# Kernel optimization log

Hardware: AMD Instinct MI355X
Metric: run time of the kernel (lower is better)

## Reference

```python
"""One inference step of a 4-layer hybrid streaming encoder trunk (YOCO-style dual path).

Layers 0..N_A_LAYERS-1: HGRN2 gated linear recurrence with state expansion (mixer A).
Layers N_A_LAYERS..DEPTH-1: forgetting attention (FoX, mixer B) that all read ONE shared
K/V + per-head log-forget stream, projected once from the residual stream after the last
mixer-A layer. Every layer: x += W_out( mixer(RMSNorm(x)) * silu(gate) ); then a
per-layer input embedding is added: x += sigmoid(RMSNorm(x) W_pg) * (p[i] W_pin). Final RMSNorm.

Inputs:
  x_prompt   (BATCH, SEQ, D_MODEL)          first SEQ frames of BATCH new streams
  x_sample   (DEC_BATCH, DEC_SEQ, D_MODEL)  next DEC_SEQ frames of DEC_BATCH running streams
  state_hgrn (N_A_LAYERS, DEC_BATCH, H_A, K_A, V_A)   HGRN2 recurrent state per A layer
  cache_k    (DEC_BATCH, PAST_LEN, H_B, D_HEAD_B)     shared FoX keys of past frames
  cache_v    (DEC_BATCH, PAST_LEN, H_B, D_HEAD_B)     shared FoX values of past frames
  cache_logf (DEC_BATCH, PAST_LEN, H_B)               shared per-row per-head log forget values
  p_prompt   (DEPTH, BATCH, SEQ, D_PLE), p_sample (DEPTH, DEC_BATCH, DEC_SEQ, D_PLE)
  followed by the weights.
Output tuple:
  (y_prompt (BATCH, SEQ, D_MODEL),
   y_sample (DEC_BATCH, DEC_SEQ, D_MODEL),
   state_hgrn_prompt (N_A_LAYERS, BATCH, H_A, K_A, V_A),
   state_hgrn_sample (N_A_LAYERS, DEC_BATCH, H_A, K_A, V_A),
   k_prompt (BATCH, SEQ, H_B, D_HEAD_B), v_prompt (BATCH, SEQ, H_B, D_HEAD_B),
   logf_prompt (BATCH, SEQ, H_B),
   k_sample (DEC_BATCH, DEC_SEQ, H_B, D_HEAD_B), v_sample (DEC_BATCH, DEC_SEQ, H_B, D_HEAD_B),
   logf_sample (DEC_BATCH, DEC_SEQ, H_B))
"""
import jax, jax.numpy as jnp
from jax import lax

D_MODEL = 2048
BATCH = 2
SEQ = 16384
DEPTH = 4
DEC_BATCH = 16
DEC_SEQ = 64
PAST_LEN = 1024

CHUNK = 64
N_A_LAYERS = DEPTH // 2
N_B_LAYERS = DEPTH - N_A_LAYERS
EXPAND = 128
H_A = D_MODEL // EXPAND
K_A = EXPAND
V_A = D_MODEL // H_A
H_B = 16
D_HEAD_B = D_MODEL // H_B
QBLOCK = 128
D_PLE = 256
FORGET_BIAS_INIT = 3.0
EPS = 1e-6


def rmsnorm(x, g):
    xf = x.astype(jnp.float32)
    y = xf * lax.rsqrt(jnp.mean(xf * xf, axis=-1, keepdims=True) + EPS)
    return (y * g.astype(jnp.float32)).astype(x.dtype)


def hgrn2_chunk(S, inp):
    """Exact per-token recurrence S_t = diag(f_t) S_{t-1} + k_t v_t^T, o_t = S_t^T q_t over one block.
    S: (B,H,K,V) f32; q,k,g: (B,H,L,K) with g = log f <= 0; v: (B,H,L,V)."""
    q, k, g, v = inp
    L = q.shape[2]
    G = jnp.cumsum(g, axis=2)
    causal = jnp.tril(jnp.ones((L, L), dtype=bool))
    diff = G[:, :, :, None, :] - G[:, :, None, :, :]
    decay = jnp.exp(jnp.where(causal[:, :, None], diff, -jnp.inf))
    A = jnp.einsum('bhtk,bhsk,bhtsk->bhts', q, k, decay)
    o = jnp.einsum('bhts,bhsv->bhtv', A, v) + jnp.einsum('bhtk,bhkv->bhtv', q * jnp.exp(G), S)
    G_last = G[:, :, -1:, :]
    S_new = jnp.exp(G_last[:, :, 0, :])[..., None] * S + jnp.einsum(
        'bhsk,bhsv->bhkv', k * jnp.exp(G_last - G), v)
    return S_new, o


def hgrn2_layer(x, S0, g_norm, w_in, lb, g_out, w_out):
    B, T, _ = x.shape
    z = rmsnorm(x, g_norm) @ w_in
    q, fl, i, gate = jnp.split(z, 4, axis=-1)
    lbf = lb.astype(jnp.float32)
    f = lbf + (1.0 - lbf) * jax.nn.sigmoid(fl.astype(jnp.float32))
    g = jnp.log(f)
    k = 1.0 - f
    q = jax.nn.silu(q.astype(jnp.float32))
    L = min(CHUNK, T)
    nc = T // L

    def blocks(a, d):
        a = a.astype(jnp.float32).reshape(B, nc, L, H_A, d)
        return jnp.transpose(a, (1, 0, 3, 2, 4))

    S_fin, o = lax.scan(hgrn2_chunk, S0.astype(jnp.float32),
                        (blocks(q, K_A), blocks(k, K_A), blocks(g, K_A), blocks(i, V_A)))
    o = jnp.transpose(o, (1, 0, 3, 2, 4)).reshape(B, T, H_A, V_A)
    o = o * lax.rsqrt(jnp.mean(o * o, axis=-1, keepdims=True) + EPS)
    o = o.reshape(B, T, D_MODEL) * g_out.astype(jnp.float32)
    y = (o * jax.nn.silu(gate.astype(jnp.float32))).astype(x.dtype) @ w_out
    return x + y, S_fin


def shared_kv(x, g_kv, w_kv, b_f):
    B, T, _ = x.shape
    z = rmsnorm(x, g_kv) @ w_kv
    k = z[..., :D_MODEL].reshape(B, T, H_B, D_HEAD_B)
    v = z[..., D_MODEL:2 * D_MODEL].reshape(B, T, H_B, D_HEAD_B)
    logf = jax.nn.log_sigmoid(z[..., 2 * D_MODEL:].astype(jnp.float32) + b_f.astype(jnp.float32))
    return k, v, logf


def fox_attention(q, k_all, v_all, dq, dkT, q_off):
    """q: (B,T,H,Dh); k_all,v_all: (B,Lk,H,Dh); dq: (B,T,H) cumulative log-forget at queries;
    dkT: (B,H,Lk) cumulative log-forget at keys. Per-frame causal."""
    B, T, H, Dh = q.shape
    Lk = k_all.shape[1]
    k_pos = jnp.arange(Lk)
    blk = min(QBLOCK, T)
    nb = T // blk
    qb = jnp.moveaxis(q.reshape(B, nb, blk, H, Dh), 1, 0)
    dqb = jnp.moveaxis(dq.reshape(B, nb, blk, H), 1, 0)
    pos = (q_off + jnp.arange(T)).reshape(nb, blk)
    scale = Dh ** -0.5

    def one_block(args):
        qi, dqi, pi = args
        s = jnp.einsum('bqhd,bkhd->bhqk', qi, k_all, preferred_element_type=jnp.float32) * scale
        s = s + jnp.transpose(dqi, (0, 2, 1))[..., None] - dkT[:, :, None, :]
        mask = k_pos[None, :] <= pi[:, None]
        s = jnp.where(mask, s, -jnp.inf)
        pr = jax.nn.softmax(s, axis=-1)
        return jnp.einsum('bhqk,bkhd->bqhd', pr.astype(v_all.dtype), v_all)

    o = lax.map(one_block, (qb, dqb, pos))
    return jnp.moveaxis(o, 0, 1).reshape(B, T, H, Dh)


def fox_layer(x, k_all, v_all, dq, dkT, q_off, g_norm, w_in, w_out):
    B, T, _ = x.shape
    z = rmsnorm(x, g_norm) @ w_in
    q, gate = jnp.split(z, 2, axis=-1)
    o = fox_attention(q.reshape(B, T, H_B, D_HEAD_B), k_all, v_all, dq, dkT, q_off)
    o = o.reshape(B, T, D_MODEL).astype(jnp.float32) * jax.nn.silu(gate.astype(jnp.float32))
    return x + o.astype(x.dtype) @ w_out


def ple_add(x, p_i, w_pin, g_pg, w_pg):
    e = (p_i @ w_pin).astype(jnp.float32)
    gate = jax.nn.sigmoid((rmsnorm(x, g_pg) @ w_pg).astype(jnp.float32))
    return x + (gate * e).astype(x.dtype)


def trunk(x, p, hgrn_s0, past_k, past_v, past_logf,
          g_norm_a, w_in_a, lb_logits, g_out_a, w_out_a, g_kv, w_kv, b_f,
          g_norm_b, w_in_b, w_out_b, w_ple_in, g_ple, w_ple_gate, g_final):
    lbs = jnp.cumsum(jax.nn.softmax(lb_logits.astype(jnp.float32), axis=0), axis=0)
    lbs = lbs - lbs[:1]
    hgrn_states = []
    for layer in range(DEPTH):
        if layer < N_A_LAYERS:
            x, s = hgrn2_layer(x, hgrn_s0[layer], g_norm_a[layer], w_in_a[layer], lbs[layer],
                               g_out_a[layer], w_out_a[layer])
            hgrn_states.append(s)
        else:
            j = layer - N_A_LAYERS
            x = fox_layer(x, k_all, v_all, dq, dkT, q_off, g_norm_b[j], w_in_b[j], w_out_b[j])
        x = ple_add(x, p[layer], w_ple_in[layer], g_ple[layer], w_ple_gate[layer])
        if layer == N_A_LAYERS - 1:
            k_new, v_new, logf_new = shared_kv(x, g_kv, w_kv, b_f)
            if past_k is None:
                k_all, v_all, logf_all, q_off = k_new, v_new, logf_new, 0
            else:
                k_all = jnp.concatenate([past_k.astype(k_new.dtype), k_new], axis=1)
                v_all = jnp.concatenate([past_v.astype(v_new.dtype), v_new], axis=1)
                logf_all = jnp.concatenate([past_logf.astype(jnp.float32), logf_new], axis=1)
                q_off = past_k.shape[1]
            dcum = jnp.cumsum(logf_all, axis=1)
            dq = dcum[:, q_off:]
            dkT = jnp.transpose(dcum, (0, 2, 1))
    y = rmsnorm(x, g_final)
    return y, jnp.stack(hgrn_states), k_new, v_new, logf_new


def setup_inputs(seed: int = 0) -> dict:
    key = jax.random.key(seed)
    ks = jax.random.split(key, 32)
    f32 = jnp.float32

    def nrm(k, shape, scale):
        return jax.random.normal(k, shape, f32) * scale

    D = D_MODEL
    return {
        "x_prompt": nrm(ks[0], (BATCH, SEQ, D), 1.0),
        "x_sample": nrm(ks[1], (DEC_BATCH, DEC_SEQ, D), 1.0),
        "state_hgrn": nrm(ks[2], (N_A_LAYERS, DEC_BATCH, H_A, K_A, V_A), 0.5),
        "cache_k": nrm(ks[3], (DEC_BATCH, PAST_LEN, H_B, D_HEAD_B), 1.0),
        "cache_v": nrm(ks[4], (DEC_BATCH, PAST_LEN, H_B, D_HEAD_B), 1.0),
        "cache_logf": jax.nn.log_sigmoid(FORGET_BIAS_INIT + nrm(ks[5], (DEC_BATCH, PAST_LEN, H_B), 1.0)),
        "p_prompt": nrm(ks[6], (DEPTH, BATCH, SEQ, D_PLE), 1.0),
        "p_sample": nrm(ks[7], (DEPTH, DEC_BATCH, DEC_SEQ, D_PLE), 1.0),
        "g_norm_a": 1.0 + nrm(ks[8], (N_A_LAYERS, D), 0.01),
        "w_in_a": nrm(ks[9], (N_A_LAYERS, D, 4 * D), D ** -0.5),
        "lb_logits": nrm(ks[10], (N_A_LAYERS, D), 1.0),
        "g_out_a": 1.0 + nrm(ks[11], (N_A_LAYERS, D), 0.01),
        "w_out_a": nrm(ks[12], (N_A_LAYERS, D, D), D ** -0.5),
        "g_kv": 1.0 + nrm(ks[13], (D,), 0.01),
        "w_kv": nrm(ks[14], (D, 2 * D + H_B), D ** -0.5),
        "b_f": FORGET_BIAS_INIT + nrm(ks[15], (H_B,), 0.1),
        "g_norm_b": 1.0 + nrm(ks[16], (N_B_LAYERS, D), 0.01),
        "w_in_b": nrm(ks[17], (N_B_LAYERS, D, 2 * D), D ** -0.5),
        "w_out_b": nrm(ks[18], (N_B_LAYERS, D, D), D ** -0.5),
        "w_ple_in": nrm(ks[19], (DEPTH, D_PLE, D), D_PLE ** -0.5),
        "g_ple": 1.0 + nrm(ks[20], (DEPTH, D), 0.01),
        "w_ple_gate": nrm(ks[21], (DEPTH, D, D), D ** -0.5),
        "g_final": 1.0 + nrm(ks[22], (D,), 0.01),
    }


def reference(x_prompt, x_sample, state_hgrn, cache_k, cache_v, cache_logf, p_prompt, p_sample,
              g_norm_a, w_in_a, lb_logits, g_out_a, w_out_a, g_kv, w_kv, b_f,
              g_norm_b, w_in_b, w_out_b, w_ple_in, g_ple, w_ple_gate, g_final):
    s0_prompt = jnp.zeros((N_A_LAYERS, x_prompt.shape[0], H_A, K_A, V_A), jnp.float32)
    y_prompt, state_hgrn_prompt, k_prompt, v_prompt, logf_prompt = trunk(
        x_prompt, p_prompt, s0_prompt, None, None, None,
        g_norm_a, w_in_a, lb_logits, g_out_a, w_out_a, g_kv, w_kv, b_f,
        g_norm_b, w_in_b, w_out_b, w_ple_in, g_ple, w_ple_gate, g_final)
    y_sample, state_hgrn_sample, k_sample, v_sample, logf_sample = trunk(
        x_sample, p_sample, state_hgrn, cache_k, cache_v, cache_logf,
        g_norm_a, w_in_a, lb_logits, g_out_a, w_out_a, g_kv, w_kv, b_f,
        g_norm_b, w_in_b, w_out_b, w_ple_in, g_ple, w_ple_gate, g_final)
    return (y_prompt, y_sample, state_hgrn_prompt, state_hgrn_sample,
            k_prompt, v_prompt, logf_prompt, k_sample, v_sample, logf_sample)
```

## Files before the change

kernel.hip:

```cpp
#ifndef EMU_HOST
#include <hip/hip_runtime.h>
#endif
#include <cstdio>
#include <cstdint>

constexpr int D = 2048, H = 16, HD = 128, DPLE = 256;
constexpr int NBP = 2, TP = 16384, MP = NBP * TP;
constexpr int NBS = 16, TS = 64, MS = NBS * TS;
constexpr int M = MP + MS;
constexpr int PAST = 1024, LKS = PAST + TS;
constexpr int NSEG = 16, SEGC = 16, CH = 64;
constexpr int NKVQ = 8448;
constexpr float EPS = 1e-6f;
constexpr float LOG2E = 1.4426950408889634f;

constexpr size_t O_YP = 0, O_YS = O_YP + (size_t)MP * D, O_STP = O_YS + (size_t)MS * D, O_STS = O_STP + (size_t)2 * NBP * H * HD * HD,
                 O_KP = O_STS + (size_t)2 * NBS * H * HD * HD, O_VP = O_KP + (size_t)MP * D, O_LFP = O_VP + (size_t)MP * D, O_KS = O_LFP + (size_t)MP * H,
                 O_VS = O_KS + (size_t)MS * D, O_LFS = O_VS + (size_t)MS * D, O_END = O_LFS + (size_t)MS * H;
static_assert(O_END == 217595904ull, "output size");

constexpr size_t MiB = 1u << 20;
constexpr size_t WS_CTL = 0, CTL_ZERO_BYTES = 3 * MiB;
constexpr size_t WS_SS = 1 * MiB;
constexpr size_t WS_LBV = 3 * MiB;
constexpr size_t WS_GSEG = 3 * MiB + 64 * 1024;
constexpr size_t WS_DP = 4 * MiB, WS_DS = 6 * MiB, WS_LF = 8 * MiB;
constexpr size_t WS_WAIN = 12 * MiB, WS_WAOUT = 76 * MiB, WS_WKVQ = 92 * MiB, WS_WBIN1 = 125 * MiB, WS_WBOUT = 141 * MiB, WS_WPIN = 157 * MiB, WS_WPG = 161 * MiB;
constexpr size_t WS_X = 193 * MiB, WS_XB = 457 * MiB, WS_ZQ = 589 * MiB, WS_ZG = 721 * MiB, WS_ZV = 853 * MiB, WS_ZGATE = 985 * MiB, WS_OB = 1117 * MiB, WS_EB = 1249 * MiB;
constexpr size_t WS_PB = 1381 * MiB, WS_KS = 1447 * MiB, WS_VS = 1515 * MiB, WS_LSEG = 1583 * MiB, WS_SSTART = 1615 * MiB, WS_XB2 = 1647 * MiB, WS_END = 1779 * MiB;
constexpr size_t WS_KP = WS_ZG, WS_VP = WS_ZV;
static_assert(WS_SS + 9ull * M * 4 <= CTL_ZERO_BYTES && (size_t)M * D * 2 == 132 * MiB && (size_t)NKVQ * D * 2 <= 33 * MiB && (size_t)NBS * LKS * D * 2 <= 68 * MiB, "ws map");
constexpr int CW_TMO = 0, CW_BAR = 4096, CW_KMAX = 8192;

constexpr int RING_BYTES = 131072, LDSCTL_OFF = RING_BYTES, MISC_OFF = LDSCTL_OFF + 320, LDS_BYTES = 147456, NWAVES = 8;

typedef unsigned short bf16_t;
typedef short bf16x8 __attribute__((ext_vector_type(8)));
typedef float f32x4 __attribute__((ext_vector_type(4)));
typedef float f32x2 __attribute__((ext_vector_type(2)));
typedef unsigned u32x4 __attribute__((ext_vector_type(4)));
typedef unsigned u32x2 __attribute__((ext_vector_type(2)));
typedef _Float16 h16x2 __attribute__((ext_vector_type(2)));

#ifndef EMU_HOST
#define DEV __device__ __forceinline__
#define GAS __attribute__((address_space(1)))
#define LAS __attribute__((address_space(3)))
#define BLOCK_SYNC() __syncthreads()
#define SHFL_XOR(v, m) __shfl_xor((v), (m))
#define MFMA16(a, b, c) __builtin_amdgcn_mfma_f32_16x16x32_bf16((a), (b), (c), 0, 0, 0)
#define ATOMIC_ADD_F32(p, v) ((void)__hip_atomic_fetch_add((p), (v), __ATOMIC_RELAXED, __HIP_MEMORY_SCOPE_AGENT))
#define ATOMIC_MAX_U32(p, v) ((void)__hip_atomic_fetch_max((p), (v), __ATOMIC_RELAXED, __HIP_MEMORY_SCOPE_AGENT))
DEV float fexp(float x) { return __expf(x); }
DEV float fexp2(float x) { return __builtin_amdgcn_exp2f(x); }
DEV float flog(float x) { return __logf(x); }
DEV float frcp(float x) { return __builtin_amdgcn_rcpf(x); }
DEV float frsq(float x) { return __builtin_amdgcn_rsqf(x); }
DEV unsigned pk2(float lo, float hi) { unsigned r; asm volatile("v_cvt_pk_bf16_f32 %0, %1, %2" : "=v"(r) : "v"(lo), "v"(hi)); return r; }
#endif
DEV float bf_lo(unsigned w) { return __builtin_bit_cast(float, w << 16); }
DEV float bf_hi(unsigned w) { return __builtin_bit_cast(float, w & 0xffff0000u); }
DEV float bf2f(bf16_t b) { return __builtin_bit_cast(float, (unsigned)b << 16); }
DEV unsigned pkh2(float lo, float hi) { h16x2 t = {(_Float16)lo, (_Float16)hi}; return __builtin_bit_cast(unsigned, t); }
DEV float h_lo(unsigned w) { h16x2 t = __builtin_bit_cast(h16x2, w); return (float)t.x; }
DEV float h_hi(unsigned w) { h16x2 t = __builtin_bit_cast(h16x2, w); return (float)t.y; }
DEV float sigmoidf_(float z) { return frcp(1.0f + fexp(-z)); }
DEV float siluf_(float z) { return z * frcp(1.0f + fexp(-z)); }

#ifndef EMU_HOST
namespace pg8 {
#define PG8_LAS __attribute__((address_space(3)))
typedef unsigned short bf16_t;
typedef short bf16x8 __attribute__((ext_vector_type(8)));
typedef float f32x4 __attribute__((ext_vector_type(4)));
typedef unsigned u32x4 __attribute__((ext_vector_type(4)));
constexpr int BM = 256, BK = 64, HALF = 128, HTB = HALF * BK * 2  , STAGE_BYTES = 8 * HTB, NXCD = 8, WGM = 8;

__host__ __device__ __forceinline__ int lds_byte(int r, int c) { const int st = (r >> 4) * 2 + (c >> 5), rr = r & 15, cc = c & 31, ob = rr * 64 + cc * 2; return st * 1024 + (ob ^ (((ob >> 9) & 1) << 5)); }
__host__ __device__ __forceinline__ void stage_rc(int b, int& R, int& C) { const int st = b / 1024, sb = b % 1024, swz = sb ^ (((sb >> 9) & 1) << 5); R = (st >> 1) * 16 + swz / 64; C = (st & 1) * 32 + (swz % 64) / 2; }
__host__ __device__ __forceinline__ int perm32(int rho) { const int n = rho >> 4, i = rho & 15; return 8 * (i >> 2) + 4 * n + (i & 3); }

struct Unit { int pm, pn; };
struct Gemm { const bf16_t* A; const bf16_t* Bt; int M, N, K; };

struct StaticOrder {
    int nM, nN, nwg, G, c;
    __host__ __device__ void init(int M, int N, int G_, int c_) { nM = M / BM; nN = N / BM; nwg = nM * nN; G = G_; c = c_; }
    __host__ __device__ bool next(int i, Unit& u) const {
        const long L = (long)i * G + c; if (L >= nwg) return false;
        int wgid = (int)L; { const int q = nwg / NXCD, r = nwg % NXCD, xcd = wgid % NXCD, off = wgid / NXCD; wgid = (xcd < r ? xcd * (q + 1) : r * (q + 1) + (xcd - r) * q) + off; }
        const int nig = WGM * nN, gid = wgid / nig, fm = gid * WGM, gsz = (nM - fm) < WGM ? (nM - fm) : WGM;
        u.pm = fm + ((wgid % nig) % gsz); u.pn = (wgid % nig) / gsz; return true;
    }
    __device__ __forceinline__ void a_ready(const Unit&) const {}
    __device__ __forceinline__ void done(const Unit&) const {}
};

__device__ __forceinline__ unsigned cvt_pk_bf16(float lo, float hi) { unsigned r; asm volatile("v_cvt_pk_bf16_f32 %0, %1, %2" : "=v"(r) : "v"(lo), "v"(hi)); return r; }
typedef float f32x2 __attribute__((ext_vector_type(2)));

struct EpiBf16 {
    static constexpr bool PERM = true, AFTER_DRAIN = false;
    bf16_t* O; int ldc;
    __device__ __forceinline__ void operator()(const f32x4 (&acc)[2][2][4][2], const Unit& u, int wr, int wc, int fr, int fq) const {
        const int row0 = u.pm * BM + wr * 64 + fr, col0 = u.pn * BM + wc * 32 + 8 * fq;
#pragma unroll
        for (int ai = 0; ai < 2; ++ai)
#pragma unroll
            for (int m = 0; m < 4; ++m) { bf16_t* rowp = O + (size_t)(row0 + ai * HALF + m * 16) * ldc + col0;
#pragma unroll
                for (int bj = 0; bj < 2; ++bj) { const f32x4 v0 = acc[ai][bj][m][0], v1 = acc[ai][bj][m][1];
                    u32x4 w; w.x = cvt_pk_bf16(v0[0], v0[1]); w.y = cvt_pk_bf16(v0[2], v0[3]); w.z = cvt_pk_bf16(v1[0], v1[1]); w.w = cvt_pk_bf16(v1[2], v1[3]);
                    *(u32x4*)(rowp + bj * HALF) = w; } }
    }
};

struct EpiAin {
    static constexpr bool PERM = true, AFTER_DRAIN = false;
    const float* ss; const float* lb; bf16_t* zq; bf16_t* zg; bf16_t* zv; bf16_t* zgate;
    template <int TYPE> __device__ __forceinline__ void run(const f32x4 (&acc)[2][2][4][2], const Unit& u, int wr, int wc, int fr, int fq, bf16_t* base) const {
        const int ct = (u.pn & 7) * BM + wc * 32 + 8 * fq, row0 = u.pm * BM + wr * 64 + fr;
#pragma unroll
        for (int ai = 0; ai < 2; ++ai)
#pragma unroll
            for (int m = 0; m < 4; ++m) { const int row = row0 + ai * HALF + m * 16; const float rstd = frsq(ss[row] * (1.0f / D) + EPS);
                bf16_t* rowp = base + (size_t)row * D + ct;
#pragma unroll
                for (int bj = 0; bj < 2; ++bj) { f32x4 v0 = acc[ai][bj][m][0] * rstd, v1 = acc[ai][bj][m][1] * rstd; u32x4 w;
                    if (TYPE == 1) {
                        const f32x4 l0 = *(const f32x4*)(lb + ct + bj * HALF), l1 = *(const f32x4*)(lb + ct + bj * HALF + 4);
#pragma unroll
                        for (int j = 0; j < 4; ++j) { v0[j] = fmaxf(flog(l0[j] + (1.0f - l0[j]) * sigmoidf_(v0[j])), -80.0f); v1[j] = fmaxf(flog(l1[j] + (1.0f - l1[j]) * sigmoidf_(v1[j])), -80.0f); }
                        w.x = pkh2(v0[0], v0[1]); w.y = pkh2(v0[2], v0[3]); w.z = pkh2(v1[0], v1[1]); w.w = pkh2(v1[2], v1[3]);
                    } else {
                        if (TYPE == 0) {
#pragma unroll
                            for (int j = 0; j < 4; ++j) { v0[j] = siluf_(v0[j]); v1[j] = siluf_(v1[j]); } }
                        w.x = cvt_pk_bf16(v0[0], v0[1]); w.y = cvt_pk_bf16(v0[2], v0[3]); w.z = cvt_pk_bf16(v1[0], v1[1]); w.w = cvt_pk_bf16(v1[2], v1[3]);
                    }
                    *(u32x4*)(rowp + bj * HALF) = w; } }
    }
    __device__ __forceinline__ void operator()(const f32x4 (&acc)[2][2][4][2], const Unit& u, int wr, int wc, int fr, int fq) const {
        const int type = u.pn >> 3;
        if (type == 0) run<0>(acc, u, wr, wc, fr, fq, zq); else if (type == 1) run<1>(acc, u, wr, wc, fr, fq, zg); else if (type == 2) run<2>(acc, u, wr, wc, fr, fq, zv); else run<0>(acc, u, wr, wc, fr, fq, zgate);
    }
};

struct EpiBin {
    static constexpr bool PERM = true, AFTER_DRAIN = false;
    const float* ss; int tbase; bf16_t* kp; bf16_t* vp; bf16_t* ks; bf16_t* vs; bf16_t* zq; bf16_t* zgate; float* out; float* lf; const float* bf;
    template <int TYPE> __device__ __forceinline__ void run(const f32x4 (&acc)[2][2][4][2], const Unit& u, int wr, int wc, int fr, int fq) const {
        const int ct = (u.pn & 7) * BM + wc * 32 + 8 * fq, row0 = u.pm * BM + wr * 64 + fr; const bool smp = u.pm >= MP / BM;
#pragma unroll
        for (int ai = 0; ai < 2; ++ai)
#pragma unroll
            for (int m = 0; m < 4; ++m) { const int row = row0 + ai * HALF + m * 16; const float rstd = frsq(ss[row] * (1.0f / D) + EPS);
                const int ms = row - MP;
                if (TYPE == 4) {
                    if (wc == 0 && fq < 2) { const f32x4 v0 = acc[ai][0][m][0] * rstd + *(const f32x4*)(bf + 8 * fq), v1 = acc[ai][0][m][1] * rstd + *(const f32x4*)(bf + 8 * fq + 4); f32x4 r0, r1;
#pragma unroll
                        for (int j = 0; j < 4; ++j) { r0[j] = fminf(v0[j], 0.f) - log1pf(expf(-fabsf(v0[j]))); r1[j] = fminf(v1[j], 0.f) - log1pf(expf(-fabsf(v1[j]))); }
                        float* o = smp ? out + O_LFS + (size_t)ms * H + 8 * fq : out + O_LFP + (size_t)row * H + 8 * fq; float* l = lf + (size_t)row * H + 8 * fq;
                        *(f32x4*)o = r0; *(f32x4*)(o + 4) = r1; *(f32x4*)l = r0; *(f32x4*)(l + 4) = r1; }
                } else {
                    bf16_t* rowp; float* orow = nullptr;
                    if (TYPE == 0 || TYPE == 1) {
                        if (smp) { const size_t kr = (size_t)(ms / TS) * LKS + PAST + (ms % TS); rowp = (TYPE == 0 ? ks : vs) + kr * D + ct; orow = out + (TYPE == 0 ? O_KS : O_VS) + (size_t)ms * D + ct; }
                        else { rowp = (TYPE == 0 ? kp : vp) + (size_t)row * D + ct; orow = out + (TYPE == 0 ? O_KP : O_VP) + (size_t)row * D + ct; }
                    } else rowp = (TYPE == 2 ? zq : zgate) + (size_t)row * D + ct;
#pragma unroll
                    for (int bj = 0; bj < 2; ++bj) { f32x4 v0 = acc[ai][bj][m][0] * rstd, v1 = acc[ai][bj][m][1] * rstd;
                        if (TYPE == 0 || TYPE == 1) { *(f32x4*)(orow + bj * HALF) = v0; *(f32x4*)(orow + bj * HALF + 4) = v1; }
                        if (TYPE == 3) {
#pragma unroll
                            for (int j = 0; j < 4; ++j) { v0[j] = siluf_(v0[j]); v1[j] = siluf_(v1[j]); } }
                        u32x4 w; w.x = cvt_pk_bf16(v0[0], v0[1]); w.y = cvt_pk_bf16(v0[2], v0[3]); w.z = cvt_pk_bf16(v1[0], v1[1]); w.w = cvt_pk_bf16(v1[2], v1[3]);
                        *(u32x4*)(rowp + bj * HALF) = w; }
                } }
    }
    __device__ __forceinline__ void operator()(const f32x4 (&acc)[2][2][4][2], const Unit& u, int wr, int wc, int fr, int fq) const {
        const int type = (u.pn >> 3) + tbase;
        if (type == 0) run<0>(acc, u, wr, wc, fr, fq); else if (type == 1) run<1>(acc, u, wr, wc, fr, fq); else if (type == 2) run<2>(acc, u, wr, wc, fr, fq); else if (type == 3) run<3>(acc, u, wr, wc, fr, fq); else run<4>(acc, u, wr, wc, fr, fq);
    }
};

template <bool PLE> struct EpiRes {
    static constexpr bool PERM = false, AFTER_DRAIN = false;
    const float* xin_p; const float* xin_s; float* xout_p; float* xout_s; bf16_t* xb; float* ss_out; const float* ss_in; const bf16_t* e;
    __device__ __forceinline__ void operator()(const f32x4 (&acc)[2][2][4][2], const Unit& u, int wr, int wc, int fr, int fq) const {
        const int row0 = u.pm * BM + wr * 64 + fr, col0 = u.pn * BM + wc * 32 + 4 * fq; const bool smp = u.pm >= MP / BM;
        const float* xi = smp ? xin_s : xin_p; float* xo = smp ? xout_s : xout_p; const int rsub = smp ? MP : 0;
        float sacc[8];
#pragma unroll
        for (int ai = 0; ai < 2; ++ai)
#pragma unroll
            for (int m = 0; m < 4; ++m) { const int row = row0 + ai * HALF + m * 16; const size_t off = (size_t)row * D + col0, offx = (size_t)(row - rsub) * D + col0;
                float rstd = 1.f; if (PLE) rstd = frsq(ss_in[row] * (1.0f / D) + EPS);
                float s = 0.f;
#pragma unroll
                for (int bj = 0; bj < 2; ++bj)
#pragma unroll
                    for (int n = 0; n < 2; ++n) { const int o = bj * HALF + n * 16; const f32x4 xv = *(const f32x4*)(xi + offx + o); f32x4 a = acc[ai][bj][m][n];
                        if (PLE) { const u32x2 ev = *(const u32x2*)(e + off + o); a = a * rstd;
                            a[0] = sigmoidf_(a[0]) * bf_lo(ev.x); a[1] = sigmoidf_(a[1]) * bf_hi(ev.x); a[2] = sigmoidf_(a[2]) * bf_lo(ev.y); a[3] = sigmoidf_(a[3]) * bf_hi(ev.y); }
                        const f32x4 xn = xv + a; *(f32x4*)(xo + offx + o) = xn;
                        u32x2 w; w.x = cvt_pk_bf16(xn[0], xn[1]); w.y = cvt_pk_bf16(xn[2], xn[3]); *(u32x2*)(xb + off + o) = w;
                        s += (xn[0] * xn[0] + xn[1] * xn[1]) + (xn[2] * xn[2] + xn[3] * xn[3]); }
                s += __shfl_xor(s, 16); s += __shfl_xor(s, 32); sacc[ai * 4 + m] = s; }
#pragma unroll
        for (int j = 0; j < 2; ++j) { const float v = fq == 0 ? sacc[4 * j] : fq == 1 ? sacc[4 * j + 1] : fq == 2 ? sacc[4 * j + 2] : sacc[4 * j + 3];
            __hip_atomic_fetch_add(ss_out + row0 + j * HALF + fq * 16, v, __ATOMIC_RELAXED, __HIP_MEMORY_SCOPE_AGENT); }
    }
};

template <class Epi, class Sched, bool ALIGN_EPI = false, bool SP2 = false>
__device__ __forceinline__ void gemm_phase(PG8_LAS unsigned char* lds, const Gemm g, const Sched& S, const Epi& E, const int wave_in) {
    int tid_; asm volatile("v_mbcnt_lo_u32_b32 %0, -1, 0\n\tv_mbcnt_hi_u32_b32 %0, -1, %0" : "=v"(tid_)); tid_ += wave_in * 64;
    const int tid = tid_, wid = __builtin_amdgcn_readfirstlane(tid >> 6), lane = tid & 63, wr = wid >> 2, wc = wid & 3, fr = lane & 15, fq = lane >> 4;
    const int K = g.K, nt = K / BK;
    unsigned voffA[2], voffB[2];
#pragma unroll
    for (int i = 0; i < 2; ++i) { int R, C; stage_rc(tid * 16 + i * 8192, R, C); const int Rb = Epi::PERM ? ((R & ~31) + perm32(R & 31)) : R;
        voffA[i] = (unsigned)(R * K + C) * 2u; voffB[i] = (unsigned)(Rb * K + C) * 2u; }
    const size_t kstep = (size_t)(BK * 2);
    const size_t hstep = (size_t)HALF * K * 2;
    const size_t tstep = 2 * hstep;
    const unsigned ldsw = (unsigned)wid * 1024u;
    const int aoff = lds_byte(wr * 64 + fr, fq * 8), boff = lds_byte(wc * 32 + fr, fq * 8);
#define PG8_SA(b, h) (((b) * 2 + (h)) * HTB)
#define PG8_SB(b, h) ((4 + (b) * 2 + (h)) * HTB)
#define PG8_STAGE(bufoff, gbase, voff) do { _Pragma("unroll") for (int _i = 0; _i < 2; ++_i) \
        __builtin_amdgcn_global_load_lds((const unsigned*)((const char*)(gbase) + (voff)[_i]), (PG8_LAS unsigned*)(lds + (bufoff) + ldsw + _i * 8192), 16, 0, 0); } while (0)
#define PG8_LDA(dst, b, h) do { _Pragma("unroll") for (int m = 0; m < 4; ++m) _Pragma("unroll") for (int k = 0; k < 2; ++k) dst[m][k] = *(const PG8_LAS bf16x8*)(lds + PG8_SA(b, h) + aoff + m * 2048 + k * 1024); } while (0)
#define PG8_LDB(dst, b, h) do { _Pragma("unroll") for (int n = 0; n < 2; ++n) _Pragma("unroll") for (int k = 0; k < 2; ++k) dst[n][k] = *(const PG8_LAS bf16x8*)(lds + PG8_SB(b, h) + boff + n * 2048 + k * 1024); } while (0)
#define PG8_MMA(ai, bj, At, Bt) do { __builtin_amdgcn_s_setprio(1); _Pragma("unroll") for (int m = 0; m < 4; ++m) _Pragma("unroll") for (int n = 0; n < 2; ++n) _Pragma("unroll") for (int k = 0; k < 2; ++k) \
        acc[ai][bj][m][n] = __builtin_amdgcn_mfma_f32_16x16x32_bf16(Bt[n][k], At[m][k], acc[ai][bj][m][n], 0, 0, 0); __builtin_amdgcn_s_setprio(0); } while (0)
#define PG8_WAIT_V(n) asm volatile("s_waitcnt vmcnt(" #n ")" ::: "memory")
#define PG8_WAIT_L(n) asm volatile("s_waitcnt lgkmcnt(" #n ")" ::: "memory")
#define PG8_BAR __builtin_amdgcn_s_barrier()
#define PG8_SCHED __builtin_amdgcn_sched_barrier(0)
    Unit cur, nxt; int ui = 0;
    if (!S.next(0, cur)) return;
    f32x4 acc[2][2][4][2];
#pragma unroll
    for (int a = 0; a < 2; ++a)
#pragma unroll
        for (int b = 0; b < 2; ++b)
#pragma unroll
            for (int m = 0; m < 4; ++m)
#pragma unroll
                for (int n = 0; n < 2; ++n) acc[a][b][m][n] = (f32x4){0.f, 0.f, 0.f, 0.f};
    bf16x8 At[4][2], B0[2][2], B1[2][2];
    const char* cA = (const char*)g.A + (size_t)cur.pm * tstep; const char* cB = (const char*)g.Bt + (size_t)cur.pn * tstep;
    S.a_ready(cur);
    if constexpr (SP2) {
        PG8_STAGE(PG8_SB(0, 0), cB, voffB); PG8_STAGE(PG8_SB(0, 1), cB + hstep, voffB); PG8_STAGE(PG8_SA(0, 0), cA, voffA); PG8_STAGE(PG8_SA(0, 1), cA + hstep, voffA);
        if (wr == 1) PG8_BAR;
        PG8_WAIT_V(2); PG8_BAR;
        PG8_STAGE(PG8_SB(1, 0), cB + kstep, voffB); PG8_STAGE(PG8_SA(1, 0), cA + kstep, voffA); PG8_STAGE(PG8_SB(1, 1), cB + hstep + kstep, voffB);
        PG8_WAIT_V(6); PG8_BAR;
    } else {
        PG8_STAGE(PG8_SB(0, 0), cB, voffB); PG8_STAGE(PG8_SA(0, 0), cA, voffA); PG8_STAGE(PG8_SB(0, 1), cB + hstep, voffB); PG8_STAGE(PG8_SA(0, 1), cA + hstep, voffA);
        if (wr == 1) PG8_BAR;
        PG8_WAIT_V(4); PG8_BAR;
        PG8_STAGE(PG8_SB(1, 0), cB + kstep, voffB); PG8_STAGE(PG8_SA(1, 0), cA + kstep, voffA); PG8_STAGE(PG8_SB(1, 1), cB + hstep + kstep, voffB);
        PG8_WAIT_V(6); PG8_BAR;
    }
    for (;;) {
        const bool has_next = S.next(ui + 1, nxt);
        const char* nA = has_next ? (const char*)g.A + (size_t)nxt.pm * tstep : cA; const char* nB = has_next ? (const char*)g.Bt + (size_t)nxt.pn * tstep : cB;
        for (int t = 0; t < nt; t += 2) {
            const bool last = (t == nt - 2);
            const char* a1 = cA + (size_t)(t + 1) * kstep;
            const char* a2 = last ? nA : cA + (size_t)(t + 2) * kstep; const char* b2 = last ? nB : cB + (size_t)(t + 2) * kstep;
            const char* a3 = a2 + kstep; const char* b3 = b2 + kstep;
            if (last && has_next) S.a_ready(nxt);
            if constexpr (SP2) {
            PG8_LDB(B0, 0, 0); PG8_LDB(B1, 0, 1); PG8_SCHED; PG8_LDA(At, 0, 0); PG8_STAGE(PG8_SA(1, 1), a1 + hstep, voffA);
            PG8_WAIT_V(8); PG8_WAIT_L(0); PG8_BAR; PG8_MMA(0, 0, At, B0); PG8_MMA(0, 1, At, B1); PG8_BAR; PG8_SCHED;
            PG8_LDA(At, 0, 1); PG8_STAGE(PG8_SB(0, 0), b2, voffB); PG8_STAGE(PG8_SB(0, 1), b2 + hstep, voffB); PG8_STAGE(PG8_SA(0, 0), a2, voffA);
            PG8_WAIT_V(8); PG8_WAIT_L(0); PG8_BAR; PG8_MMA(1, 0, At, B0); PG8_MMA(1, 1, At, B1); PG8_BAR; PG8_SCHED;
            PG8_LDB(B0, 1, 0); PG8_LDB(B1, 1, 1); PG8_SCHED; PG8_LDA(At, 1, 0); PG8_STAGE(PG8_SA(0, 1), a2 + hstep, voffA);
            PG8_WAIT_V(8); PG8_WAIT_L(0); PG8_BAR; PG8_MMA(0, 0, At, B0); PG8_MMA(0, 1, At, B1); PG8_BAR; PG8_SCHED;
            PG8_LDA(At, 1, 1); PG8_STAGE(PG8_SB(1, 0), b3, voffB); PG8_STAGE(PG8_SB(1, 1), b3 + hstep, voffB); PG8_STAGE(PG8_SA(1, 0), a3, voffA);
            PG8_WAIT_V(8); PG8_WAIT_L(0); PG8_BAR; PG8_MMA(1, 0, At, B0); PG8_MMA(1, 1, At, B1); PG8_BAR; PG8_SCHED;
            } else {
            PG8_LDB(B0, 0, 0); PG8_SCHED; PG8_LDA(At, 0, 0); PG8_STAGE(PG8_SA(1, 1), a1 + hstep, voffA);
            PG8_WAIT_L(8); PG8_BAR; PG8_WAIT_L(0); PG8_MMA(0, 0, At, B0); PG8_BAR; PG8_SCHED;
            PG8_LDB(B1, 0, 1); PG8_STAGE(PG8_SB(0, 0), b2, voffB);
            PG8_BAR; PG8_WAIT_L(0); PG8_MMA(0, 1, At, B1); PG8_BAR;
            PG8_LDA(At, 0, 1); PG8_STAGE(PG8_SA(0, 0), a2, voffA);
            PG8_BAR; PG8_WAIT_L(0); PG8_MMA(1, 0, At, B0); PG8_BAR; PG8_SCHED;
            PG8_STAGE(PG8_SB(0, 1), b2 + hstep, voffB);
            PG8_WAIT_V(6); PG8_BAR; PG8_MMA(1, 1, At, B1); PG8_BAR;
            PG8_LDB(B0, 1, 0); PG8_SCHED; PG8_LDA(At, 1, 0); PG8_STAGE(PG8_SA(0, 1), a2 + hstep, voffA);
            PG8_WAIT_L(8); PG8_BAR; PG8_WAIT_L(0); PG8_MMA(0, 0, At, B0); PG8_BAR; PG8_SCHED;
            PG8_LDB(B1, 1, 1); PG8_STAGE(PG8_SB(1, 0), b3, voffB);
            PG8_BAR; PG8_WAIT_L(0); PG8_MMA(0, 1, At, B1); PG8_BAR;
            PG8_LDA(At, 1, 1); PG8_STAGE(PG8_SA(1, 0), a3, voffA);
            PG8_BAR; PG8_WAIT_L(0); PG8_MMA(1, 0, At, B0); PG8_BAR; PG8_SCHED;
            PG8_STAGE(PG8_SB(1, 1), b3 + hstep, voffB);
            PG8_WAIT_V(6); PG8_BAR; PG8_MMA(1, 1, At, B1); PG8_BAR;
            }
        }
        if constexpr (ALIGN_EPI) { if (wr == 0) PG8_BAR; }
        if constexpr (!Epi::AFTER_DRAIN) { E(acc, cur, wr, wc, fr, fq); S.done(cur); }
        if (!has_next) break;
#pragma unroll
        for (int a = 0; a < 2; ++a)
#pragma unroll
            for (int b = 0; b < 2; ++b)
#pragma unroll
                for (int m = 0; m < 4; ++m)
#pragma unroll
                    for (int n = 0; n < 2; ++n) acc[a][b][m][n] = (f32x4){0.f, 0.f, 0.f, 0.f};
        cur = nxt; cA = nA; cB = nB; ++ui;
        if constexpr (ALIGN_EPI) { if (wr == 1) PG8_BAR; }
    }
    PG8_WAIT_V(0);
    if constexpr (!ALIGN_EPI) { if (wr == 0) PG8_BAR; }
    PG8_BAR;
    if constexpr (Epi::AFTER_DRAIN) { E.fused(acc, cur, wr, wc, fr, fq, lds, wid, lane); S.done(cur); }
#undef PG8_SA
#undef PG8_SB
#undef PG8_STAGE
#undef PG8_LDA
#undef PG8_LDB
#undef PG8_MMA
#undef PG8_WAIT_V
#undef PG8_WAIT_L
#undef PG8_BAR
#undef PG8_SCHED
}
}
#endif
#ifndef EMU_HOST
#define SCHED_FENCE() __builtin_amdgcn_sched_barrier(0)
#define OPAQUE(v) asm volatile("" : "+v"(v))
#define UNIFORM(x) __builtin_amdgcn_readfirstlane(x)
#define WAVE_ALL(p) (__all(p) != 0)
#else
#define SCHED_FENCE() do {} while (0)
#define OPAQUE(v) do {} while (0)
#define UNIFORM(x) (x)
#define WAVE_ALL(p) (p)
#endif
constexpr int HG_QM = 0, HG_KM = 17408, HG_KMT = 34816, HG_VT = 53248, HG_A = 71680, HG_VEC = 80896, HG_GSUM = 82432, HG_OSQ = 86528, HG_END = 88576;
static_assert(HG_END <= RING_BYTES, "HGRN LDS");

template <bool FULL>
DEV void hgrn_unit(LAS unsigned char* lds, int tid, const bf16_t* zq, const bf16_t* zg, const bf16_t* zv, const bf16_t* zgate, const float* gout, bf16_t* ob,
                   int rowbase, int nchunks, int h, const float* s_init, float* s_out, float* gseg_out) {
    OPAQUE(tid);
    const int lane = tid & 63, w = UNIFORM(tid >> 6), l16 = lane & 15, q4 = lane >> 4, kp = tid & 63, tg = w;
    f32x4 S[8];
#pragma unroll
    for (int kb = 0; kb < 8; ++kb)
#pragma unroll
        for (int r = 0; r < 4; ++r) S[kb][r] = s_init ? s_init[(size_t)(16 * kb + 4 * q4 + r) * HD + 16 * w + l16] : 0.f;
    unsigned pq[8], pg[8], pv[8];
    const size_t colq = (size_t)h * HD + 2 * kp;
#pragma unroll
    for (int i = 0; i < 8; ++i) { const size_t o = (size_t)(rowbase + 8 * tg + i) * D + colq; pg[i] = *(const unsigned*)(zg + o); pv[i] = *(const unsigned*)(zv + o); if (FULL) pq[i] = *(const unsigned*)(zq + o); }
    float gs0 = 0.f, gs1 = 0.f;
    for (int c = 0; c < nchunks; ++c) {
        float G0[8], G1[8], g0[8], g1[8];
        { float c0 = 0.f, c1 = 0.f;
#pragma unroll
          for (int i = 0; i < 8; ++i) { g0[i] = h_lo(pg[i]); g1[i] = h_hi(pg[i]); c0 += g0[i]; c1 += g1[i]; G0[i] = c0; G1[i] = c1; }
          *(LAS f32x2*)(lds + HG_GSUM + (tg * 128 + 2 * kp) * 4) = (f32x2){c0, c1}; }
        BLOCK_SYNC();
        float P0 = 0.f, P1 = 0.f, T0 = 0.f, T1 = 0.f, M0 = 0.f, M1 = 0.f;
#pragma unroll
        for (int j = 0; j < 8; ++j) { const f32x2 s = *(const LAS f32x2*)(lds + HG_GSUM + (j * 128 + 2 * kp) * 4); if (j < tg) { P0 += s.x; P1 += s.y; } if (j < 4) { M0 += s.x; M1 += s.y; } T0 += s.x; T1 += s.y; }
        unsigned kmw[8];
#pragma unroll
        for (int i = 0; i < 8; ++i) { const int t = 8 * tg + i; const float Gt0 = P0 + G0[i], Gt1 = P1 + G1[i];
            const float ek0 = fexp(fminf(M0 - Gt0, 80.f)), ek1 = fexp(fminf(M1 - Gt1, 80.f));
            kmw[i] = pk2((1.f - fexp(g0[i])) * ek0, (1.f - fexp(g1[i])) * ek1);
            if (FULL) { const float eq0 = fexp(fminf(Gt0 - M0, 80.f)), eq1 = fexp(fminf(Gt1 - M1, 80.f));
                *(LAS unsigned*)(lds + HG_QM + t * 272 + 4 * kp) = pk2(bf_lo(pq[i]) * eq0, bf_hi(pq[i]) * eq1);
                *(LAS unsigned*)(lds + HG_KM + t * 272 + 4 * kp) = kmw[i]; } }
        { u32x4 a, b;
          a.x = (kmw[0] & 0xffffu) | (kmw[1] << 16); a.y = (kmw[2] & 0xffffu) | (kmw[3] << 16); a.z = (kmw[4] & 0xffffu) | (kmw[5] << 16); a.w = (kmw[6] & 0xffffu) | (kmw[7] << 16);
          b.x = (kmw[0] >> 16) | (kmw[1] & 0xffff0000u); b.y = (kmw[2] >> 16) | (kmw[3] & 0xffff0000u); b.z = (kmw[4] >> 16) | (kmw[5] & 0xffff0000u); b.w = (kmw[6] >> 16) | (kmw[7] & 0xffff0000u);
          *(LAS u32x4*)(lds + HG_KMT + (2 * kp) * 144 + tg * 16) = a; *(LAS u32x4*)(lds + HG_KMT + (2 * kp + 1) * 144 + tg * 16) = b;
          a.x = (pv[0] & 0xffffu) | (pv[1] << 16); a.y = (pv[2] & 0xffffu) | (pv[3] << 16); a.z = (pv[4] & 0xffffu) | (pv[5] << 16); a.w = (pv[6] & 0xffffu) | (pv[7] << 16);
          b.x = (pv[0] >> 16) | (pv[1] & 0xffff0000u); b.y = (pv[2] >> 16) | (pv[3] & 0xffff0000u); b.z = (pv[4] >> 16) | (pv[5] & 0xffff0000u); b.w = (pv[6] >> 16) | (pv[7] & 0xffff0000u);
          *(LAS u32x4*)(lds + HG_VT + (2 * kp) * 144 + tg * 16) = a; *(LAS u32x4*)(lds + HG_VT + (2 * kp + 1) * 144 + tg * 16) = b; }
        if (tg == 0) { LAS float* vec = (LAS float*)(lds + HG_VEC);
            *(LAS f32x2*)(vec + 2 * kp) = (f32x2){fexp(M0), fexp(M1)}; *(LAS f32x2*)(vec + 128 + 2 * kp) = (f32x2){fexp(T0), fexp(T1)}; *(LAS f32x2*)(vec + 256 + 2 * kp) = (f32x2){fexp(T0 - M0), fexp(T1 - M1)};
            gs0 += T0; gs1 += T1; }
        if (c + 1 < nchunks) {
#pragma unroll
            for (int i = 0; i < 8; ++i) { const size_t o = (size_t)(rowbase + (c + 1) * CH + 8 * tg + i) * D + colq; pg[i] = *(const unsigned*)(zg + o); pv[i] = *(const unsigned*)(zv + o); if (FULL) pq[i] = *(const unsigned*)(zq + o); } }
        BLOCK_SYNC();
        if (FULL) { const int tb = w & 3;
#pragma unroll
            for (int sbi = 0; sbi < 2; ++sbi) { const int sb = 2 * (w >> 2) + sbi;
                if (sb <= tb) { f32x4 acc = {0.f, 0.f, 0.f, 0.f};
#pragma unroll
                    for (int st = 0; st < 4; ++st) { const bf16x8 a = *(const LAS bf16x8*)(lds + HG_KM + (16 * sb + l16) * 272 + (32 * st + 8 * q4) * 2), b = *(const LAS bf16x8*)(lds + HG_QM + (16 * tb + l16) * 272 + (32 * st + 8 * q4) * 2);
                        acc = MFMA16(a, b, acc); }
                    if (sb == tb) {
#pragma unroll
                        for (int r = 0; r < 4; ++r) if (4 * q4 + r > l16) acc[r] = 0.f; }
                    *(LAS u32x2*)(lds + HG_A + (16 * tb + l16) * 144 + (16 * sb + 4 * q4) * 2) = (u32x2){pk2(acc[0], acc[1]), pk2(acc[2], acc[3])};
                } else if ((sb >> 1) <= (tb >> 1)) *(LAS u32x2*)(lds + HG_A + (16 * tb + l16) * 144 + (16 * sb + 4 * q4) * 2) = (u32x2){0u, 0u};
            }
            BLOCK_SYNC(); }
        const LAS float* vec = (const LAS float*)(lds + HG_VEC);
        bf16x8 vtf[2];
#pragma unroll
        for (int ss = 0; ss < 2; ++ss) vtf[ss] = *(const LAS bf16x8*)(lds + HG_VT + (16 * w + l16) * 144 + (32 * ss + 8 * q4) * 2);
        f32x4 o[4];
        if (FULL) {
            bf16x8 bfr[4];
#pragma unroll
            for (int j = 0; j < 4; ++j) { const f32x4 e0 = *(const LAS f32x4*)(vec + 32 * j + 4 * q4), e1 = *(const LAS f32x4*)(vec + 32 * j + 16 + 4 * q4);
                u32x4 t; t.x = pk2(S[2 * j][0] * e0[0], S[2 * j][1] * e0[1]); t.y = pk2(S[2 * j][2] * e0[2], S[2 * j][3] * e0[3]); t.z = pk2(S[2 * j + 1][0] * e1[0], S[2 * j + 1][1] * e1[1]); t.w = pk2(S[2 * j + 1][2] * e1[2], S[2 * j + 1][3] * e1[3]);
                bfr[j] = __builtin_bit_cast(bf16x8, t); }
#pragma unroll
            for (int tb = 0; tb < 4; ++tb) { f32x4 acc = {0.f, 0.f, 0.f, 0.f};
#pragma unroll
                for (int j = 0; j < 4; ++j) { const u32x2 a0 = *(const LAS u32x2*)(lds + HG_QM + (16 * tb + l16) * 272 + (32 * j + 4 * q4) * 2), a1 = *(const LAS u32x2*)(lds + HG_QM + (16 * tb + l16) * 272 + (32 * j + 16 + 4 * q4) * 2);
                    const u32x4 t = {a0.x, a0.y, a1.x, a1.y}; acc = MFMA16(__builtin_bit_cast(bf16x8, t), bfr[j], acc); }
#pragma unroll
                for (int ss = 0; ss < 2; ++ss) if (ss == 0 || tb >= 2) { const bf16x8 a = *(const LAS bf16x8*)(lds + HG_A + (16 * tb + l16) * 144 + (32 * ss + 8 * q4) * 2); acc = MFMA16(a, vtf[ss], acc); }
                o[tb] = acc; SCHED_FENCE(); }
        }
#pragma unroll
        for (int kb = 0; kb < 8; ++kb) { f32x4 u = {0.f, 0.f, 0.f, 0.f};
#pragma unroll
            for (int ss = 0; ss < 2; ++ss) { const bf16x8 a = *(const LAS bf16x8*)(lds + HG_KMT + (16 * kb + l16) * 144 + (32 * ss + 8 * q4) * 2); u = MFMA16(a, vtf[ss], u); }
            const f32x4 av = *(const LAS f32x4*)(vec + 128 + 16 * kb + 4 * q4), bv = *(const LAS f32x4*)(vec + 256 + 16 * kb + 4 * q4);
#pragma unroll
            for (int r = 0; r < 4; ++r) S[kb][r] = av[r] * S[kb][r] + bv[r] * u[r]; SCHED_FENCE(); }
        if (FULL) {
#pragma unroll
            for (int tb = 0; tb < 4; ++tb)
#pragma unroll
                for (int r = 0; r < 4; ++r) { float sq = o[tb][r] * o[tb][r]; sq += SHFL_XOR(sq, 1); sq += SHFL_XOR(sq, 2); sq += SHFL_XOR(sq, 4); sq += SHFL_XOR(sq, 8);
                    if (l16 == 0) *(LAS float*)(lds + HG_OSQ + ((16 * tb + 4 * q4 + r) * 8 + w) * 4) = sq; }
            BLOCK_SYNC();
            const int col = h * HD + 16 * w + l16; const float gv = gout[col];
#pragma unroll
            for (int tb = 0; tb < 4; ++tb)
#pragma unroll
                for (int r = 0; r < 4; ++r) { const int t = 16 * tb + 4 * q4 + r; const f32x4 s0 = *(const LAS f32x4*)(lds + HG_OSQ + t * 32), s1 = *(const LAS f32x4*)(lds + HG_OSQ + t * 32 + 16);
                    const float tot = ((s0[0] + s0[1]) + (s0[2] + s0[3])) + ((s1[0] + s1[1]) + (s1[2] + s1[3])); const float rstd = frsq(tot * (1.0f / HD) + EPS);
                    const size_t oo = (size_t)(rowbase + c * CH + t) * D + col;
                    ob[oo] = (bf16_t)(pk2(o[tb][r] * rstd * gv * bf2f(zgate[oo]), 0.f) & 0xffffu); }
        }
    }
    if (s_out) {
#pragma unroll
        for (int kb = 0; kb < 8; ++kb)
#pragma unroll
            for (int r = 0; r < 4; ++r) s_out[(size_t)(16 * kb + 4 * q4 + r) * HD + 16 * w + l16] = S[kb][r]; }
    if (gseg_out && tg == 0) { gseg_out[2 * kp] = gs0; gseg_out[2 * kp + 1] = gs1; }
    BLOCK_SYNC();
}

DEV void hgrn_scan(int gtid, int GT, const float* lseg, const float* gseg, float* sstart) {
    OPAQUE(gtid);
    for (int e = gtid; e < 32 * HD * HD; e += GT) { const int stream = e >> 14, kv = e & 16383, k = kv >> 7; float s = 0.f;
        for (int j = 0; j < NSEG - 1; ++j) { const size_t sj = (size_t)stream * NSEG + j; s = fexp(gseg[sj * HD + k]) * s + lseg[(sj << 14) + kv]; sstart[((sj + 1) << 14) + kv] = s; } }
}

template <int PT>
DEV void cumsum_unit(LAS unsigned char* lds, int tid, const float* a, int na, int sa, const float* b, int sb, int n, float* dst) {
    OPAQUE(tid);
    LAS double* part = (LAS double*)lds; LAS double* grp = part + 512;
    float v[PT]; double loc = 0.0;
#pragma unroll
    for (int i = 0; i < PT; ++i) { const int p = tid * PT + i; v[i] = p < n ? (p < na ? a[(size_t)p * sa] : b[(size_t)(p - na) * sb]) : 0.f; loc += (double)v[i]; }
    part[tid] = loc;
    BLOCK_SYNC();
    double pre = 0.0; const int g0 = tid & ~15;
    for (int j = g0; j < tid; ++j) pre += part[j];
    if ((tid & 15) == 15) grp[tid >> 4] = pre + loc;
    BLOCK_SYNC();
    for (int j = 0; j < (tid >> 4); ++j) pre += grp[j];
#pragma unroll
    for (int i = 0; i < PT; ++i) { const int p = tid * PT + i; pre += (double)v[i]; if (p < n) dst[p] = (float)pre; }
    BLOCK_SYNC();
}

DEV void knorm_unit(int tid, const bf16_t* Kb, int nkeys, unsigned* dst) {
    OPAQUE(tid);
    const int sub = tid & 15, kr = tid >> 4; float mx = 0.f;
    for (int k0 = 0; k0 < nkeys; k0 += 32) { const u32x4 t = *(const u32x4*)(Kb + (size_t)(k0 + kr) * D + sub * 8); float s = 0.f;
#pragma unroll
        for (int e = 0; e < 4; ++e) { const float a = bf_lo(t[e]), b = bf_hi(t[e]); s += a * a + b * b; }
        s += SHFL_XOR(s, 1); s += SHFL_XOR(s, 2); s += SHFL_XOR(s, 4); s += SHFL_XOR(s, 8); mx = fmaxf(mx, s); }
    mx = fmaxf(mx, SHFL_XOR(mx, 16)); mx = fmaxf(mx, SHFL_XOR(mx, 32));
    if ((tid & 63) == 0) ATOMIC_MAX_U32(dst, __builtin_bit_cast(unsigned, mx));
}

constexpr int AT_K = 0, AT_VT = 17408, AT_DK = 35840, AT_FLAG = 36096, AT_END = 36160;
constexpr float PRUNE_T2 = 36.0f;
DEV void attn_block(LAS unsigned char* lds, int tid, const bf16_t* Q, const bf16_t* gate, bf16_t* O, const bf16_t* Kb, const bf16_t* Vb, const float* Dc, int qpos0, int nrows, float kmax) {
    OPAQUE(tid);
    const int lane = tid & 63, w = UNIFORM(tid >> 6), l16 = lane & 15, q4 = lane >> 4, dp = tid & 63, kg = w;
    const bool active = 32 * w < nrows;
    const int ntiles = (qpos0 + nrows + 63) >> 6;
    constexpr float C2 = 0.08838834764831845f * LOG2E;
    bf16x8 Qf[2][4]; float Dq2[2], mrun[2], lrun[2], cb[2]; f32x4 Oa[2][8];
#pragma unroll
    for (int qb = 0; qb < 2; ++qb) { const int r = active ? 32 * w + 16 * qb + l16 : 0;
#pragma unroll
        for (int st = 0; st < 4; ++st) Qf[qb][st] = *(const bf16x8*)(Q + (size_t)r * D + 32 * st + 8 * q4);
        Dq2[qb] = Dc[qpos0 + r] * LOG2E; mrun[qb] = -1e30f; lrun[qb] = 0.f;
        { float q2 = 0.f;
#pragma unroll
          for (int st = 0; st < 4; ++st) { const u32x4 t = __builtin_bit_cast(u32x4, Qf[qb][st]);
#pragma unroll
              for (int e = 0; e < 4; ++e) { const float a = bf_lo(t[e]), b = bf_hi(t[e]); q2 += a * a + b * b; } }
          q2 += SHFL_XOR(q2, 16); q2 += SHFL_XOR(q2, 32); cb[qb] = sqrtf(q2) * kmax * C2 + Dq2[qb]; }
#pragma unroll
        for (int db = 0; db < 8; ++db) Oa[qb][db] = (f32x4){0.f, 0.f, 0.f, 0.f}; }
    u32x4 pk_[2]; unsigned pv[8]; float pd = 0.f;
    const int krow = tid >> 4, kc16 = tid & 15;
#define AT_LOAD(j) do { _Pragma("unroll") for (int i = 0; i < 2; ++i) pk_[i] = *(const u32x4*)(Kb + (size_t)(64 * (j) + krow + 32 * i) * D + kc16 * 8); \
        _Pragma("unroll") for (int i = 0; i < 8; ++i) pv[i] = *(const unsigned*)(Vb + (size_t)(64 * (j) + 8 * kg + i) * D + 2 * dp); \
        if (tid < 64) pd = Dc[64 * (j) + tid] * LOG2E; } while (0)
    AT_LOAD(ntiles - 1);
    const int ks_ = kg >> 2, kq = kg & 3, hb = kq >> 1;
    const int vpos0 = (32 * ks_ + 16 * (kq & 1) + 4 * hb) * 2, vpos1 = vpos0 + 16;
    if (tid < 8) *(LAS unsigned*)(lds + AT_FLAG + tid * 4) = 0u;
    for (int j = ntiles - 1; j >= 0; --j) {
        BLOCK_SYNC();
        { const u32x4 f0 = *(const LAS u32x4*)(lds + AT_FLAG), f1 = *(const LAS u32x4*)(lds + AT_FLAG + 16);
          if (UNIFORM((f0.x & f0.y & f0.z & f0.w & f1.x & f1.y & f1.z & f1.w) != 0u)) break; }
#pragma unroll
        for (int i = 0; i < 2; ++i) *(LAS u32x4*)(lds + AT_K + (krow + 32 * i) * 272 + kc16 * 16) = pk_[i];
        { u32x2 a, b;
          a.x = (pv[0] & 0xffffu) | (pv[1] << 16); a.y = (pv[2] & 0xffffu) | (pv[3] << 16); b.x = (pv[4] & 0xffffu) | (pv[5] << 16); b.y = (pv[6] & 0xffffu) | (pv[7] << 16);
          *(LAS u32x2*)(lds + AT_VT + (2 * dp) * 144 + vpos0) = a; *(LAS u32x2*)(lds + AT_VT + (2 * dp) * 144 + vpos1) = b;
          a.x = (pv[0] >> 16) | (pv[1] & 0xffff0000u); a.y = (pv[2] >> 16) | (pv[3] & 0xffff0000u); b.x = (pv[4] >> 16) | (pv[5] & 0xffff0000u); b.y = (pv[6] >> 16) | (pv[7] & 0xffff0000u);
          *(LAS u32x2*)(lds + AT_VT + (2 * dp + 1) * 144 + vpos0) = a; *(LAS u32x2*)(lds + AT_VT + (2 * dp + 1) * 144 + vpos1) = b; }
        if (tid < 64) *(LAS float*)(lds + AT_DK + tid * 4) = pd;
        BLOCK_SYNC();
        if (j > 0) AT_LOAD(j - 1);
        bool done = true;
        if (active && 64 * j <= qpos0 + 32 * w + 31) {
            f32x4 s[2][4];
#pragma unroll
            for (int kb = 0; kb < 4; ++kb) { bf16x8 kf[4];
#pragma unroll
                for (int st = 0; st < 4; ++st) kf[st] = *(const LAS bf16x8*)(lds + AT_K + (16 * kb + l16) * 272 + (32 * st + 8 * q4) * 2);
#pragma unroll
                for (int qb = 0; qb < 2; ++qb) { f32x4 acc = {0.f, 0.f, 0.f, 0.f};
#pragma unroll
                    for (int st = 0; st < 4; ++st) acc = MFMA16(kf[st], Qf[qb][st], acc);
                    s[qb][kb] = acc; } SCHED_FENCE(); }
            const bool need_mask = 64 * j + 63 > qpos0 + 32 * w;
#pragma unroll
            for (int qb = 0; qb < 2; ++qb) { const int qpos = qpos0 + 32 * w + 16 * qb + l16; float mx = -__builtin_inff();
#pragma unroll
                for (int kb = 0; kb < 4; ++kb) { const f32x4 dk = *(const LAS f32x4*)(lds + AT_DK + (16 * kb + 4 * q4) * 4);
#pragma unroll
                    for (int r = 0; r < 4; ++r) { float v = s[qb][kb][r] * C2 + (Dq2[qb] - dk[r]); if (need_mask && 64 * j + 16 * kb + 4 * q4 + r > qpos) v = -__builtin_inff(); s[qb][kb][r] = v; mx = fmaxf(mx, v); } }
                mx = fmaxf(mx, SHFL_XOR(mx, 16)); mx = fmaxf(mx, SHFL_XOR(mx, 32));
                const float mn = fmaxf(mrun[qb], mx), alpha = fexp2(mrun[qb] - mn); mrun[qb] = mn; float ps = 0.f;
#pragma unroll
                for (int kb = 0; kb < 4; ++kb)
#pragma unroll
                    for (int r = 0; r < 4; ++r) { const float p = fexp2(s[qb][kb][r] - mn); s[qb][kb][r] = p; ps += p; }
                lrun[qb] = lrun[qb] * alpha + ps;
#pragma unroll
                for (int db = 0; db < 8; ++db) Oa[qb][db] = Oa[qb][db] * alpha; }
            bf16x8 pf[2][2];
#pragma unroll
            for (int qb = 0; qb < 2; ++qb)
#pragma unroll
                for (int ks = 0; ks < 2; ++ks) { u32x4 t; t.x = pk2(s[qb][2 * ks][0], s[qb][2 * ks][1]); t.y = pk2(s[qb][2 * ks][2], s[qb][2 * ks][3]); t.z = pk2(s[qb][2 * ks + 1][0], s[qb][2 * ks + 1][1]); t.w = pk2(s[qb][2 * ks + 1][2], s[qb][2 * ks + 1][3]);
                    pf[qb][ks] = __builtin_bit_cast(bf16x8, t); }
#pragma unroll
            for (int db = 0; db < 8; ++db)
#pragma unroll
                for (int ks = 0; ks < 2; ++ks) { const bf16x8 a = *(const LAS bf16x8*)(lds + AT_VT + (16 * db + l16) * 144 + (32 * ks + 8 * q4) * 2);
#pragma unroll
                    for (int qb = 0; qb < 2; ++qb) Oa[qb][db] = MFMA16(a, pf[qb][ks], Oa[qb][db]); if (ks == 1) SCHED_FENCE(); }
        }
        if (active) { const float dk0 = *(const LAS float*)(lds + AT_DK);
            done = (cb[0] - dk0 - mrun[0] < -PRUNE_T2) && (cb[1] - dk0 - mrun[1] < -PRUNE_T2); }
        { const bool wdone = WAVE_ALL(done); if (lane == 0) *(LAS unsigned*)(lds + AT_FLAG + w * 4) = wdone ? 1u : 0u; }
    }
#undef AT_LOAD
    if (active) {
#pragma unroll
        for (int qb = 0; qb < 2; ++qb) { float l = lrun[qb]; l += SHFL_XOR(l, 16); l += SHFL_XOR(l, 32); const float inv = 1.0f / l; const size_t ro = (size_t)(32 * w + 16 * qb + l16) * D;
#pragma unroll
            for (int db = 0; db < 8; ++db) { const u32x2 gt = *(const u32x2*)(gate + ro + 16 * db + 4 * q4); const f32x4 ov = Oa[qb][db] * inv;
                *(u32x2*)(O + ro + 16 * db + 4 * q4) = (u32x2){pk2(ov[0] * bf_lo(gt.x), ov[1] * bf_hi(gt.x)), pk2(ov[2] * bf_lo(gt.y), ov[3] * bf_hi(gt.y))}; } }
    }
    BLOCK_SYNC();
}
#ifndef EMU_HOST
#define RLX_AGENT __ATOMIC_RELAXED, __HIP_MEMORY_SCOPE_AGENT
#define LDS_WAIT() asm volatile("s_waitcnt lgkmcnt(0)" ::: "memory")
typedef GAS unsigned gu32;
#define XB_TMO      128
#define XB_XCNT(j)  (256  + 64 * (j))
#define XB_XSUB(j)  (1280 + 64 * (j))
#define XB_XGEN(j)  (2304 + 64 * (j))
#define XB_TOP      3328
#define XB_TOPGEN   3392
#define XCD_BAR_WORDS 3456
#define XB_SPIN_CAP (1u << 18)

__device__ __forceinline__ unsigned xb_ld(unsigned* p)              { return __hip_atomic_load(p, __ATOMIC_RELAXED, __HIP_MEMORY_SCOPE_AGENT); }
__device__ __forceinline__ unsigned xb_add(unsigned* p, unsigned v) { return __hip_atomic_fetch_add(p, v, __ATOMIC_RELAXED, __HIP_MEMORY_SCOPE_AGENT); }
__device__ __forceinline__ unsigned xb_xcc_id() { return (unsigned)__builtin_amdgcn_s_getreg((3 << 11) | 20) & 0xFu; }
#define XB_SPIN(cond, bar) do { unsigned _sp = 0; while (cond) { __builtin_amdgcn_s_sleep(1); \
    if ((++_sp & 255u) == 0u) { if (xb_ld(&(bar)[XB_TMO])) break; if (_sp > XB_SPIN_CAP) { atomicAdd(&(bar)[XB_TMO], 1u); break; } } } } while (0)

struct XcdBarrier {
    unsigned* bar; unsigned x;
    volatile LAS unsigned* st;
};

__device__ __forceinline__ XcdBarrier xcd_barrier_post(unsigned* bar, volatile LAS unsigned* st) {
    XcdBarrier b; b.bar = bar; b.x = xb_xcc_id(); b.st = st;
    if (threadIdx.x == 0) (void)xb_add(&bar[XB_XCNT(b.x)], 1u);
    return b;
}
__device__ __forceinline__ void xcd_barrier_complete(unsigned* bar, unsigned x, unsigned& nloc, unsigned& nx) {
    const unsigned G = gridDim.x * gridDim.y * gridDim.z;
    unsigned sum, cnt, mine, sp = 0u;
    for (;;) {
        sum = 0u; cnt = 0u; mine = 0u;
#pragma unroll
        for (unsigned j = 0; j < 16; ++j) { const unsigned c = xb_ld(&bar[XB_XCNT(j)]); sum += c; cnt += (c > 0u) ? 1u : 0u; mine = (j == x) ? c : mine; }
        if (sum == G) break;
        __builtin_amdgcn_s_sleep(1);
        if ((++sp & 255u) == 0u) { if (xb_ld(&bar[XB_TMO])) break; if (sp > XB_SPIN_CAP) { atomicAdd(&bar[XB_TMO], 1u); break; } }
    }
    nloc = mine > 0u ? mine : 1u; nx = cnt > 0u ? cnt : 1u;
}

__device__ __forceinline__ void xcd_barrier(const XcdBarrier& b) {
    asm volatile("s_waitcnt vmcnt(0)" ::: "memory");
    __syncthreads();
    if (threadIdx.x == 0) {
        unsigned* bar = b.bar;
        __builtin_amdgcn_s_waitcnt(0);
        unsigned nloc = b.st[0], nx = b.st[1];
        if (nloc == 0u) { xcd_barrier_complete(bar, b.x, nloc, nx); b.st[0] = nloc; b.st[1] = nx; }
        const unsigned old = xb_add(&bar[XB_XSUB(b.x)], 1u);
        const unsigned gen = old / nloc;
        if (old + 1u == (gen + 1u) * nloc) {
            __builtin_amdgcn_fence(__ATOMIC_RELEASE, "agent");
            asm volatile("s_waitcnt vmcnt(0)" ::: "memory");
            const unsigned og = xb_add(&bar[XB_TOP], 1u);
            const unsigned tg = og / nx;
            if (og + 1u == (tg + 1u) * nx) xb_add(&bar[XB_TOPGEN], 1u);
            else XB_SPIN(xb_ld(&bar[XB_TOPGEN]) == tg, bar);
            __builtin_amdgcn_fence(__ATOMIC_ACQUIRE, "agent");
            xb_add(&bar[XB_XGEN(b.x)], 1u);
            asm volatile("s_waitcnt vmcnt(0)" ::: "memory");
        } else {
            XB_SPIN(xb_ld(&bar[XB_XGEN(b.x)]) == gen, bar);
            __builtin_amdgcn_fence(__ATOMIC_ACQUIRE, "agent");
            asm volatile("s_waitcnt vmcnt(0)" ::: "memory");
        }
    }
    __syncthreads();
}


__device__ __forceinline__ void p0_transpose_item(const float* W, int K, int N, int pitch, const float* gain, bf16_t* WT, int row_off, LAS float* scr, int item, int lane) {
    const int nblk = N / 32, kb = item / nblk, nb = item % nblk, k0 = 64 * kb, n0 = 32 * nb;
#pragma unroll 8
    for (int i = 0; i < 32; ++i) { const int kk = 2 * i + (lane >> 5); const float gk = gain ? gain[k0 + kk] : 1.0f; scr[kk * 33 + (lane & 31)] = W[(size_t)(k0 + kk) * pitch + n0 + (lane & 31)] * gk; }
    LDS_WAIT(); asm volatile("" ::: "memory");
    const int c = lane & 7;
#pragma unroll
    for (int j = 0; j < 4; ++j) { const int n = (lane >> 3) + 8 * j; const LAS float* s = scr + (8 * c) * 33 + n;
        u32x4 o; o.x = pk2(s[0 * 33], s[1 * 33]); o.y = pk2(s[2 * 33], s[3 * 33]); o.z = pk2(s[4 * 33], s[5 * 33]); o.w = pk2(s[6 * 33], s[7 * 33]);
        *(u32x4*)(WT + (size_t)(row_off + n0 + n) * K + k0 + 8 * c) = o; }
    LDS_WAIT(); asm volatile("" ::: "memory");
}
__device__ __forceinline__ float wave_sum(float v) {
#pragma unroll
    for (int o = 1; o < 64; o <<= 1) v += __shfl_xor(v, o);
    return v;
}

#ifndef SITES
#define SITES 0xFFFF
#endif
#define SITE(k) ((SITES >> (k)) & 1)
struct Args { const float* in[23]; float* out; unsigned char* ws; int ph_lo, ph_hi; };
constexpr int N_PHASES = 26;
__host__ __device__ constexpr bool phase_nonempty(int p) { return !(p == 15 || p == 20 || p == 21); }

__global__ void __launch_bounds__(NWAVES * 64, 2) fwd(Args args) {
    extern __shared__ __attribute__((aligned(16))) unsigned char lds_raw[];
    LAS unsigned char* lds = (LAS unsigned char*)lds_raw;
    volatile LAS unsigned* MISC = (volatile LAS unsigned*)(lds + MISC_OFF);
    const int wave0 = __builtin_amdgcn_readfirstlane(threadIdx.x >> 6);
    const int G = gridDim.x, bx = blockIdx.x, vcu = (G % 8 == 0) ? (bx % 8) * (G / 8) + bx / 8 : bx;
    gu32* ctl = (gu32*)(args.ws + WS_CTL);
    for (int u = threadIdx.x; u < (LDS_BYTES - LDSCTL_OFF) / 4; u += NWAVES * 64) ((LAS unsigned*)(lds + LDSCTL_OFF))[u] = 0u;
    __syncthreads();
    const bool one_launch = (args.ph_lo == 0 && args.ph_hi == N_PHASES);
    XcdBarrier bar; bar.bar = (unsigned*)(ctl + CW_BAR); bar.x = 0; bar.st = nullptr;
    if (one_launch) bar = xcd_barrier_post((unsigned*)(ctl + CW_BAR), MISC + 8);
    const int lo = args.ph_lo, hi = args.ph_hi;
#define IN(k) (lo <= (k) && (k) < hi)
#define SEAM(k) do { if ((k) + 1 < hi) xcd_barrier(bar); } while (0)
#define SITE_FRAME() int tid; asm volatile("v_mbcnt_lo_u32_b32 %0, -1, 0\n\tv_mbcnt_hi_u32_b32 %0, -1, %0" : "=v"(tid)); tid += wave0 * 64; GAS unsigned char* wsb = (GAS unsigned char*)args.ws; asm volatile("" : "+s"(wsb)); \
    const int lane = tid & 63, wave = wave0, gw = vcu * NWAVES + wave, NGW = G * NWAVES, gtid = vcu * (NWAVES * 64) + tid, GT = G * NWAVES * 64; \
    (void)lane; (void)wave; (void)gw; (void)NGW; (void)gtid; (void)GT; (void)wsb
#define x_prompt (args.in[0])
#define x_sample (args.in[1])
#define state_hgrn (args.in[2])
#define cache_k (args.in[3])
#define cache_v (args.in[4])
#define cache_logf (args.in[5])
#define p_prompt (args.in[6])
#define p_sample (args.in[7])
#define g_norm_a (args.in[8])
#define w_in_a (args.in[9])
#define lb_logits (args.in[10])
#define g_out_a (args.in[11])
#define w_out_a (args.in[12])
#define g_kv (args.in[13])
#define w_kv (args.in[14])
#define b_f (args.in[15])
#define g_norm_b (args.in[16])
#define w_in_b (args.in[17])
#define w_out_b (args.in[18])
#define w_ple_in (args.in[19])
#define g_ple (args.in[20])
#define w_ple_gate (args.in[21])
#define g_final (args.in[22])
#define ss ((float*)(wsb + WS_SS))
#define lbv ((float*)(wsb + WS_LBV))
#define gseg ((float*)(wsb + WS_GSEG))
#define Dp ((float*)(wsb + WS_DP))
#define Ds ((float*)(wsb + WS_DS))
#define LF ((float*)(wsb + WS_LF))
#define W_AIN ((bf16_t*)(wsb + WS_WAIN))
#define W_AOUT ((bf16_t*)(wsb + WS_WAOUT))
#define W_KVQ ((bf16_t*)(wsb + WS_WKVQ))
#define W_BIN1 ((bf16_t*)(wsb + WS_WBIN1))
#define W_BOUT ((bf16_t*)(wsb + WS_WBOUT))
#define W_PIN ((bf16_t*)(wsb + WS_WPIN))
#define W_PG ((bf16_t*)(wsb + WS_WPG))
#define X ((float*)(wsb + WS_X))
#define XB ((bf16_t*)(wsb + WS_XB))
#define XB2 ((bf16_t*)(wsb + WS_XB2))
#define ZQ ((bf16_t*)(wsb + WS_ZQ))
#define ZG ((bf16_t*)(wsb + WS_ZG))
#define ZV ((bf16_t*)(wsb + WS_ZV))
#define ZGATE ((bf16_t*)(wsb + WS_ZGATE))
#define OB ((bf16_t*)(wsb + WS_OB))
#define EB ((bf16_t*)(wsb + WS_EB))
#define PB ((bf16_t*)(wsb + WS_PB))
#define KS ((bf16_t*)(wsb + WS_KS))
#define VS ((bf16_t*)(wsb + WS_VS))
#define KP ((bf16_t*)(wsb + WS_KP))
#define VP ((bf16_t*)(wsb + WS_VP))
#define LSEG ((float*)(wsb + WS_LSEG))
#define SSTART ((float*)(wsb + WS_SSTART))
#define out (args.out)
    if (SITE(10) && IN(0)) { SITE_FRAME();
        LAS float* scr = (LAS float*)(lds + wave * 16384);
        constexpr int I_AIN = 32 * 256, I_SQ = 32 * 64, I_KV = 32 * 128, I_PIN = 4 * 64;
        constexpr int NITEMS = 2 * I_AIN + 2 * I_SQ + 3 * I_KV + 2 * I_SQ + 4 * I_PIN + 4 * I_SQ;
        for (int it = gw; it < NITEMS; it += NGW) {
            int r = it;
            if (r < 2 * I_AIN) { const int l = r / I_AIN; p0_transpose_item(w_in_a + (size_t)l * D * 4 * D, D, 4 * D, 4 * D, g_norm_a + l * D, W_AIN + (size_t)l * 4 * D * D, 0, scr, r % I_AIN, lane); continue; } r -= 2 * I_AIN;
            if (r < 2 * I_SQ) { const int l = r / I_SQ; p0_transpose_item(w_out_a + (size_t)l * D * D, D, D, D, nullptr, W_AOUT + (size_t)l * D * D, 0, scr, r % I_SQ, lane); continue; } r -= 2 * I_SQ;
            if (r < I_KV) { p0_transpose_item(w_kv, D, 2 * D, 2 * D + H, g_kv, W_KVQ, 0, scr, r, lane); continue; } r -= I_KV;
            if (r < I_KV) { p0_transpose_item(w_in_b, D, 2 * D, 2 * D, g_norm_b, W_KVQ, 2 * D, scr, r, lane); continue; } r -= I_KV;
            if (r < I_KV) { p0_transpose_item(w_in_b + (size_t)D * 2 * D, D, 2 * D, 2 * D, g_norm_b + D, W_BIN1, 0, scr, r, lane); continue; } r -= I_KV;
            if (r < 2 * I_SQ) { const int l = r / I_SQ; p0_transpose_item(w_out_b + (size_t)l * D * D, D, D, D, nullptr, W_BOUT + (size_t)l * D * D, 0, scr, r % I_SQ, lane); continue; } r -= 2 * I_SQ;
            if (r < 4 * I_PIN) { const int l = r / I_PIN; p0_transpose_item(w_ple_in + (size_t)l * DPLE * D, DPLE, D, D, nullptr, W_PIN + (size_t)l * D * DPLE, 0, scr, r % I_PIN, lane); continue; } r -= 4 * I_PIN;
            { const int l = r / I_SQ; p0_transpose_item(w_ple_gate + (size_t)l * D * D, D, D, D, g_ple + l * D, W_PG + (size_t)l * D * D, 0, scr, r % I_SQ, lane); }
        }
        for (int e = gtid; e < 256 * D; e += GT) { const int n = e / D, k = e % D; W_KVQ[(size_t)(4 * D + n) * D + k] = n < H ? (bf16_t)(pk2(g_kv[k] * w_kv[(size_t)k * (2 * D + H) + 2 * D + n], 0.f) & 0xffffu) : (bf16_t)0; }
        for (int m = gw; m < M; m += NGW) { const float* xr = m < MP ? x_prompt + (size_t)m * D : x_sample + (size_t)(m - MP) * D; float s = 0.f;
#pragma unroll
            for (int j = 0; j < 8; ++j) { const f32x4 v = *(const f32x4*)(xr + 256 * j + 4 * lane); s += (v[0] * v[0] + v[1] * v[1]) + (v[2] * v[2] + v[3] * v[3]);
                *(u32x2*)(XB + (size_t)m * D + 256 * j + 4 * lane) = (u32x2){pk2(v[0], v[1]), pk2(v[2], v[3])}; }
            s = wave_sum(s); if (lane == 0) ss[m] = s; }
        for (size_t e = (size_t)gtid * 8; e < (size_t)4 * M * DPLE; e += (size_t)GT * 8) { const int l = (int)(e / ((size_t)M * DPLE)); const size_t r = e % ((size_t)M * DPLE); const int m = (int)(r / DPLE), c = (int)(r % DPLE);
            const float* src = m < MP ? p_prompt + ((size_t)l * MP + m) * DPLE + c : p_sample + ((size_t)l * MS + (m - MP)) * DPLE + c;
            const f32x4 a = *(const f32x4*)src, b = *(const f32x4*)(src + 4); *(u32x4*)(PB + e) = (u32x4){pk2(a[0], a[1]), pk2(a[2], a[3]), pk2(b[0], b[1]), pk2(b[2], b[3])}; }
        for (size_t e = (size_t)gtid * 8; e < (size_t)NBS * PAST * D; e += (size_t)GT * 8) { const size_t r = e / D; const int c = (int)(e % D); const size_t b = r / PAST, pos = r % PAST; const size_t d = (b * LKS + pos) * D + c;
            { const f32x4 a = *(const f32x4*)(cache_k + e), bb = *(const f32x4*)(cache_k + e + 4); *(u32x4*)(KS + d) = (u32x4){pk2(a[0], a[1]), pk2(a[2], a[3]), pk2(bb[0], bb[1]), pk2(bb[2], bb[3])}; }
            { const f32x4 a = *(const f32x4*)(cache_v + e), bb = *(const f32x4*)(cache_v + e + 4); *(u32x4*)(VS + d) = (u32x4){pk2(a[0], a[1]), pk2(a[2], a[3]), pk2(bb[0], bb[1]), pk2(bb[2], bb[3])}; } }
        for (int c = gtid; c < D; c += GT) { lbv[c] = 0.f; lbv[D + c] = 1.0f / (1.0f + expf(lb_logits[c] - lb_logits[D + c])); }
        SEAM(0);
    }

#pragma unroll 1
    for (int L = 0; L < 4; ++L) {
        const int pb = 1 + 6 * L; const bool isA = L < 2; const int j = L - 2;
        if (IN(pb)) { SITE_FRAME();
            if (SITE(0) && isA) { pg8::Gemm g{XB, W_AIN + (size_t)L * 4 * D * D, M, 4 * D, D}; pg8::StaticOrder S; S.init(M, 4 * D, G, bx);
                pg8::EpiAin E{ss + (size_t)(2 * L) * M, lbv + L * D, ZQ, ZG, ZV, ZGATE};
                pg8::gemm_phase<pg8::EpiAin, pg8::StaticOrder, true, true>(lds, g, S, E, wave0);
            } else if (SITE(1) && !isA) { const int N = (j == 0) ? NKVQ : 2 * D; pg8::Gemm g{XB, j == 0 ? W_KVQ : W_BIN1, M, N, D}; pg8::StaticOrder S; S.init(M, N, G, bx);
                pg8::EpiBin E{ss + (size_t)(2 * L) * M, j == 0 ? 0 : 2, KP, VP, KS, VS, ZQ, ZGATE, out, LF, b_f};
                pg8::gemm_phase<pg8::EpiBin, pg8::StaticOrder, true, true>(lds, g, S, E, wave0); }
            if (SITE(2)) { int kple = DPLE; asm volatile("" : "+s"(kple));
              pg8::Gemm g{PB + (size_t)L * M * DPLE, W_PIN + (size_t)L * D * DPLE, M, D, kple}; pg8::StaticOrder S; S.init(M, D, G, bx);
              pg8::EpiBf16 E{EB, D};
              pg8::gemm_phase<pg8::EpiBf16, pg8::StaticOrder, true, true>(lds, g, S, E, wave0); }
            SEAM(pb);
        }
        if (IN(pb + 1) && phase_nonempty(pb + 1)) { SITE_FRAME();
            if (SITE(3) && isA) {
                for (int u = vcu; u < 32 * (NSEG - 1); u += G) { const int stream = u / (NSEG - 1), seg = u % (NSEG - 1), b = stream >> 4, h = stream & 15;
                    hgrn_unit<false>(lds, tid, nullptr, ZG, ZV, nullptr, nullptr, nullptr, b * TP + seg * (SEGC * CH), SEGC, h, nullptr, LSEG + ((size_t)(stream * NSEG + seg) << 14), gseg + (size_t)(stream * NSEG + seg) * HD); }
            } else if (SITE(4) && !isA) {
                for (int u = vcu; u < 512 + 256; u += G) {
                    if (u < 512) { const int bh = u >> 4, c = u & 15, b = bh >> 4, h = bh & 15; knorm_unit(tid, KP + ((size_t)b * TP + c * 1024) * D + h * HD, 1024, (unsigned*)(wsb + WS_CTL) + CW_KMAX + bh); }
                    else { const int v = u - 512, b = v >> 4, h = v & 15; knorm_unit(tid, KS + (size_t)b * LKS * D + h * HD, LKS, (unsigned*)(wsb + WS_CTL) + CW_KMAX + 32 + v); } }
                for (int u = vcu; u < 32 + 256; u += G) {
                    if (u < 32) { const int b = u >> 4, h = u & 15; cumsum_unit<32>(lds, tid, LF + (size_t)b * TP * H + h, TP, H, nullptr, 0, TP, Dp + (size_t)u * TP); }
                    else { const int v = u - 32, b = v >> 4, h = v & 15; cumsum_unit<3>(lds, tid, cache_logf + (size_t)b * PAST * H + h, PAST, H, LF + (size_t)(MP + b * TS) * H + h, H, LKS, Ds + (size_t)v * LKS); } }
            }
            SEAM(pb + 1);
        }
        if (SITE(5) && IN(pb + 2) && phase_nonempty(pb + 2)) { SITE_FRAME(); hgrn_scan(gtid, GT, LSEG, gseg, SSTART); SEAM(pb + 2); }
        if (IN(pb + 3)) { SITE_FRAME();
            if (SITE(6) && isA) {
                for (int u = vcu; u < 32 * NSEG + NBS * H; u += G) {
                    if (u < 32 * NSEG) { const int stream = u / NSEG, seg = u % NSEG, b = stream >> 4, h = stream & 15;
                        hgrn_unit<true>(lds, tid, ZQ, ZG, ZV, ZGATE, g_out_a + L * D, OB, b * TP + seg * (SEGC * CH), SEGC, h, seg ? SSTART + ((size_t)(stream * NSEG + seg) << 14) : nullptr,
                                        seg == NSEG - 1 ? out + O_STP + ((size_t)(L * NBP * H + stream) << 14) : nullptr, nullptr); }
                    else { const int v = u - 32 * NSEG, b = v >> 4, h = v & 15;
                        hgrn_unit<true>(lds, tid, ZQ, ZG, ZV, ZGATE, g_out_a + L * D, OB, MP + b * TS, 1, h, state_hgrn + ((size_t)(L * NBS * H + v) << 14), out + O_STS + ((size_t)(L * NBS * H + v) << 14), nullptr); } }
            } else if (SITE(7) && !isA) {
                const float* kmx = (const float*)(wsb + WS_CTL) + CW_KMAX;
                for (int u = vcu; u < 2048 + 256; u += G) {
                    if (u < 2048) { const int bh = u >> 6, qb = u & 63, b = bh >> 4, h = bh & 15; const size_t co = (size_t)h * HD, r0 = (size_t)b * TP + 256 * qb;
                        attn_block(lds, tid, ZQ + r0 * D + co, ZGATE + r0 * D + co, OB + r0 * D + co, KP + (size_t)b * TP * D + co, VP + (size_t)b * TP * D + co, Dp + (size_t)bh * TP, 256 * qb, 256, sqrtf(kmx[bh])); }
                    else { const int v = u - 2048, b = v >> 4, h = v & 15; const size_t co = (size_t)h * HD, r0 = (size_t)MP + b * TS;
                        attn_block(lds, tid, ZQ + r0 * D + co, ZGATE + r0 * D + co, OB + r0 * D + co, KS + (size_t)b * LKS * D + co, VS + (size_t)b * LKS * D + co, Ds + (size_t)v * LKS, PAST, TS, sqrtf(kmx[32 + v])); } }
            }
            SEAM(pb + 3);
        }
        if (SITE(8) && IN(pb + 4)) { SITE_FRAME(); pg8::Gemm g{OB, (isA ? W_AOUT + (size_t)L * D * D : W_BOUT + (size_t)j * D * D), M, D, D}; pg8::StaticOrder S; S.init(M, D, G, bx);
            pg8::EpiRes<false> E{L == 0 ? x_prompt : X, L == 0 ? x_sample : X + (size_t)MP * D, X, X + (size_t)MP * D, XB2, ss + (size_t)(2 * L + 1) * M, nullptr, nullptr};
            pg8::gemm_phase<pg8::EpiRes<false>, pg8::StaticOrder, true, true>(lds, g, S, E, wave0);
            SEAM(pb + 4); }
        if (SITE(9) && IN(pb + 5)) { SITE_FRAME(); pg8::Gemm g{XB2, W_PG + (size_t)L * D * D, M, D, D}; pg8::StaticOrder S; S.init(M, D, G, bx);
            pg8::EpiRes<true> E{X, X + (size_t)MP * D, L == 3 ? out + O_YP : X, L == 3 ? out + O_YS : X + (size_t)MP * D, XB, ss + (size_t)(2 * L + 2) * M, ss + (size_t)(2 * L + 1) * M, EB};
            pg8::gemm_phase<pg8::EpiRes<true>, pg8::StaticOrder, true, true>(lds, g, S, E, wave0);
            SEAM(pb + 5); }
    }
    if (SITE(11) && IN(25)) { SITE_FRAME();
        const float* s8 = ss + (size_t)8 * M;
        for (int m = gw; m < M; m += NGW) { float* yr = out + O_YP + (size_t)m * D; const float rstd = frsq(s8[m] * (1.0f / D) + EPS);
#pragma unroll
            for (int jj = 0; jj < 8; ++jj) { const int c = 256 * jj + 4 * lane; const f32x4 v = *(const f32x4*)(yr + c), gv = *(const f32x4*)(g_final + c); *(f32x4*)(yr + c) = v * rstd * gv; } }
    }
#undef IN
#undef SEAM
}
#undef x_prompt
#undef x_sample
#undef state_hgrn
#undef cache_k
#undef cache_v
#undef cache_logf
#undef p_prompt
#undef p_sample
#undef g_norm_a
#undef w_in_a
#undef lb_logits
#undef g_out_a
#undef w_out_a
#undef g_kv
#undef w_kv
#undef b_f
#undef g_norm_b
#undef w_in_b
#undef w_out_b
#undef w_ple_in
#undef g_ple
#undef w_ple_gate
#undef g_final
#undef ss
#undef lbv
#undef gseg
#undef Dp
#undef Ds
#undef LF
#undef W_AIN
#undef W_AOUT
#undef W_KVQ
#undef W_BIN1
#undef W_BOUT
#undef W_PIN
#undef W_PG
#undef X
#undef XB
#undef XB2
#undef ZQ
#undef ZG
#undef ZV
#undef ZGATE
#undef OB
#undef EB
#undef PB
#undef KS
#undef VS
#undef KP
#undef VP
#undef LSEG
#undef SSTART
#undef out

extern "C" void kernel_launch(void* const* d_in, const int* in_sizes, int n_in, void* d_out, int out_size, void* d_ws, size_t ws_size, hipStream_t stream) {
    static int grid = 0;
    if (grid == 0) {
        if (n_in != 23 || (size_t)out_size != O_END || ws_size < WS_END) { fprintf(stderr, "kernel_launch: unexpected shapes (n_in %d, out %d, ws %zu); nothing launched\n", n_in, out_size, ws_size); grid = -1; return; }
        int dev = 0, cus = 0, per_cu = 0;
        if (hipGetDevice(&dev) != hipSuccess || hipDeviceGetAttribute(&cus, hipDeviceAttributeMultiprocessorCount, dev) != hipSuccess) { grid = -1; return; }
        if (hipFuncSetAttribute((const void*)fwd, hipFuncAttributeMaxDynamicSharedMemorySize, LDS_BYTES) != hipSuccess) { fprintf(stderr, "kernel_launch: hipFuncSetAttribute failed\n"); grid = -1; return; }
        if (hipOccupancyMaxActiveBlocksPerMultiprocessor(&per_cu, (const void*)fwd, NWAVES * 64, LDS_BYTES) != hipSuccess || per_cu < 1) { fprintf(stderr, "kernel_launch: occupancy query says %d\n", per_cu); }
        (void)hipGetLastError();
        grid = cus;
    }
    if (grid < 0) return;
    (void)hipMemsetAsync((char*)d_ws + WS_CTL, 0, CTL_ZERO_BYTES, stream);
    Args a{};
    for (int i = 0; i < 23; ++i) a.in[i] = (const float*)d_in[i];
    a.out = (float*)d_out; a.ws = (unsigned char*)d_ws;
#ifndef MK_PER_PHASE
    a.ph_lo = 0; a.ph_hi = N_PHASES;
    hipLaunchKernelGGL(fwd, dim3(grid), dim3(NWAVES * 64), LDS_BYTES, stream, a);
#else
    for (int p = 0; p < N_PHASES; ++p) { if (!phase_nonempty(p)) continue; a.ph_lo = p; a.ph_hi = p + 1; hipLaunchKernelGGL(fwd, dim3(grid), dim3(NWAVES * 64), LDS_BYTES, stream, a); }
#endif
}
#endif
```

Measured before the change: 10.11 ms.

## Preload residual into accumulators, coalesce HGRN output stores, batch epilogue loads

The residual GEMM epilogue now seeds the accumulators with the input residual in a new init hook instead of loading and adding it after the k-loop. The PLE epilogue batches its x and embedding loads per pair of rows, and the rstd sums are loaded up front in several epilogues. The HGRN output path stages normalized rows through LDS so it can write 16-byte coalesced stores, with the gate prefetched, instead of scattered 2-byte stores. The attention epilogue prefetches its gate values before computing. Repetition probes (NREP) are added but default to one pass, and the earlier residual load adds register pressure during the main loop.

Result: faster. 9.793 ms (-3.1%).

```diff
diff --git a/kernel.hip b/kernel.hip
--- a/kernel.hip
+++ b/kernel.hip
@@ -99,9 +99,20 @@
 __device__ __forceinline__ unsigned cvt_pk_bf16(float lo, float hi) { unsigned r; asm volatile("v_cvt_pk_bf16_f32 %0, %1, %2" : "=v"(r) : "v"(lo), "v"(hi)); return r; }
 typedef float f32x2 __attribute__((ext_vector_type(2)));
 
+__device__ __forceinline__ void zero_acc(f32x4 (&acc)[2][2][4][2]) {
+#pragma unroll
+    for (int a = 0; a < 2; ++a)
+#pragma unroll
+        for (int b = 0; b < 2; ++b)
+#pragma unroll
+            for (int m = 0; m < 4; ++m)
+#pragma unroll
+                for (int n = 0; n < 2; ++n) acc[a][b][m][n] = (f32x4){0.f, 0.f, 0.f, 0.f};
+}
 struct EpiBf16 {
     static constexpr bool PERM = true, AFTER_DRAIN = false;
     bf16_t* O; int ldc;
+    __device__ __forceinline__ void init(f32x4 (&acc)[2][2][4][2], const Unit&, int, int, int, int) const { zero_acc(acc); }
     __device__ __forceinline__ void operator()(const f32x4 (&acc)[2][2][4][2], const Unit& u, int wr, int wc, int fr, int fq) const {
         const int row0 = u.pm * BM + wr * 64 + fr, col0 = u.pn * BM + wc * 32 + 8 * fq;
 #pragma unroll
@@ -118,12 +129,16 @@
 struct EpiAin {
     static constexpr bool PERM = true, AFTER_DRAIN = false;
     const float* ss; const float* lb; bf16_t* zq; bf16_t* zg; bf16_t* zv; bf16_t* zgate;
+    __device__ __forceinline__ void init(f32x4 (&acc)[2][2][4][2], const Unit&, int, int, int, int) const { zero_acc(acc); }
     template <int TYPE> __device__ __forceinline__ void run(const f32x4 (&acc)[2][2][4][2], const Unit& u, int wr, int wc, int fr, int fq, bf16_t* base) const {
         const int ct = (u.pn & 7) * BM + wc * 32 + 8 * fq, row0 = u.pm * BM + wr * 64 + fr;
+        float rs[8];
+#pragma unroll
+        for (int i = 0; i < 8; ++i) rs[i] = ss[row0 + (i >> 2) * HALF + (i & 3) * 16];
 #pragma unroll
         for (int ai = 0; ai < 2; ++ai)
 #pragma unroll
-            for (int m = 0; m < 4; ++m) { const int row = row0 + ai * HALF + m * 16; const float rstd = frsq(ss[row] * (1.0f / D) + EPS);
+            for (int m = 0; m < 4; ++m) { const int row = row0 + ai * HALF + m * 16; const float rstd = frsq(rs[ai * 4 + m] * (1.0f / D) + EPS);
                 bf16_t* rowp = base + (size_t)row * D + ct;
 #pragma unroll
                 for (int bj = 0; bj < 2; ++bj) { f32x4 v0 = acc[ai][bj][m][0] * rstd, v1 = acc[ai][bj][m][1] * rstd; u32x4 w;
@@ -149,12 +164,16 @@
 struct EpiBin {
     static constexpr bool PERM = true, AFTER_DRAIN = false;
     const float* ss; int tbase; bf16_t* kp; bf16_t* vp; bf16_t* ks; bf16_t* vs; bf16_t* zq; bf16_t* zgate; float* out; float* lf; const float* bf;
+    __device__ __forceinline__ void init(f32x4 (&acc)[2][2][4][2], const Unit&, int, int, int, int) const { zero_acc(acc); }
     template <int TYPE> __device__ __forceinline__ void run(const f32x4 (&acc)[2][2][4][2], const Unit& u, int wr, int wc, int fr, int fq) const {
         const int ct = (u.pn & 7) * BM + wc * 32 + 8 * fq, row0 = u.pm * BM + wr * 64 + fr; const bool smp = u.pm >= MP / BM;
+        float rs[8];
+#pragma unroll
+        for (int i = 0; i < 8; ++i) rs[i] = ss[row0 + (i >> 2) * HALF + (i & 3) * 16];
 #pragma unroll
         for (int ai = 0; ai < 2; ++ai)
 #pragma unroll
-            for (int m = 0; m < 4; ++m) { const int row = row0 + ai * HALF + m * 16; const float rstd = frsq(ss[row] * (1.0f / D) + EPS);
+            for (int m = 0; m < 4; ++m) { const int row = row0 + ai * HALF + m * 16; const float rstd = frsq(rs[ai * 4 + m] * (1.0f / D) + EPS);
                 const int ms = row - MP;
                 if (TYPE == 4) {
                     if (wc == 0 && fq < 2) { const f32x4 v0 = acc[ai][0][m][0] * rstd + *(const f32x4*)(bf + 8 * fq), v1 = acc[ai][0][m][1] * rstd + *(const f32x4*)(bf + 8 * fq + 4); f32x4 r0, r1;
@@ -187,26 +206,51 @@
 template <bool PLE> struct EpiRes {
     static constexpr bool PERM = false, AFTER_DRAIN = false;
     const float* xin_p; const float* xin_s; float* xout_p; float* xout_s; bf16_t* xb; float* ss_out; const float* ss_in; const bf16_t* e;
+    __device__ __forceinline__ void init(f32x4 (&acc)[2][2][4][2], const Unit& u, int wr, int wc, int fr, int fq) const {
+        if (PLE) { zero_acc(acc); return; }
+        const int row0 = u.pm * BM + wr * 64 + fr, col0 = u.pn * BM + wc * 32 + 4 * fq; const bool smp = u.pm >= MP / BM;
+        const float* xi = (smp ? xin_s : xin_p) + (size_t)(row0 - (smp ? MP : 0)) * D + col0;
+#pragma unroll
+        for (int ai = 0; ai < 2; ++ai)
+#pragma unroll
+            for (int m = 0; m < 4; ++m)
+#pragma unroll
+                for (int bj = 0; bj < 2; ++bj)
+#pragma unroll
+                    for (int n = 0; n < 2; ++n) acc[ai][bj][m][n] = *(const f32x4*)(xi + (size_t)(ai * HALF + m * 16) * D + bj * HALF + n * 16);
+    }
     __device__ __forceinline__ void operator()(const f32x4 (&acc)[2][2][4][2], const Unit& u, int wr, int wc, int fr, int fq) const {
         const int row0 = u.pm * BM + wr * 64 + fr, col0 = u.pn * BM + wc * 32 + 4 * fq; const bool smp = u.pm >= MP / BM;
-        const float* xi = smp ? xin_s : xin_p; float* xo = smp ? xout_s : xout_p; const int rsub = smp ? MP : 0;
-        float sacc[8];
+        const float* xi = (smp ? xin_s : xin_p) + (size_t)(row0 - (smp ? MP : 0)) * D + col0; float* xo = (smp ? xout_s : xout_p) + (size_t)(row0 - (smp ? MP : 0)) * D + col0;
+        bf16_t* xbp = xb + (size_t)row0 * D + col0; const bf16_t* ep = e + (size_t)row0 * D + col0;
+        float sacc[8], rs[8];
+        if (PLE) {
+#pragma unroll
+            for (int i = 0; i < 8; ++i) rs[i] = ss_in[row0 + (i >> 2) * HALF + (i & 3) * 16]; }
 #pragma unroll
         for (int ai = 0; ai < 2; ++ai)
 #pragma unroll
-            for (int m = 0; m < 4; ++m) { const int row = row0 + ai * HALF + m * 16; const size_t off = (size_t)row * D + col0, offx = (size_t)(row - rsub) * D + col0;
-                float rstd = 1.f; if (PLE) rstd = frsq(ss_in[row] * (1.0f / D) + EPS);
-                float s = 0.f;
-#pragma unroll
-                for (int bj = 0; bj < 2; ++bj)
-#pragma unroll
-                    for (int n = 0; n < 2; ++n) { const int o = bj * HALF + n * 16; const f32x4 xv = *(const f32x4*)(xi + offx + o); f32x4 a = acc[ai][bj][m][n];
-                        if (PLE) { const u32x2 ev = *(const u32x2*)(e + off + o); a = a * rstd;
-                            a[0] = sigmoidf_(a[0]) * bf_lo(ev.x); a[1] = sigmoidf_(a[1]) * bf_hi(ev.x); a[2] = sigmoidf_(a[2]) * bf_lo(ev.y); a[3] = sigmoidf_(a[3]) * bf_hi(ev.y); }
-                        const f32x4 xn = xv + a; *(f32x4*)(xo + offx + o) = xn;
-                        u32x2 w; w.x = cvt_pk_bf16(xn[0], xn[1]); w.y = cvt_pk_bf16(xn[2], xn[3]); *(u32x2*)(xb + off + o) = w;
-                        s += (xn[0] * xn[0] + xn[1] * xn[1]) + (xn[2] * xn[2] + xn[3] * xn[3]); }
-                s += __shfl_xor(s, 16); s += __shfl_xor(s, 32); sacc[ai * 4 + m] = s; }
+            for (int mp = 0; mp < 2; ++mp) {
+                f32x4 xv[2][2][2]; u32x2 ev[2][2][2];
+                if (PLE) {
+#pragma unroll
+                    for (int mm = 0; mm < 2; ++mm)
+#pragma unroll
+                        for (int bj = 0; bj < 2; ++bj)
+#pragma unroll
+                            for (int n = 0; n < 2; ++n) { const size_t o = (size_t)(ai * HALF + (2 * mp + mm) * 16) * D + bj * HALF + n * 16; xv[mm][bj][n] = *(const f32x4*)(xi + o); ev[mm][bj][n] = *(const u32x2*)(ep + o); } }
+#pragma unroll
+                for (int mm = 0; mm < 2; ++mm) { const int m = 2 * mp + mm; float rstd = 1.f; if (PLE) rstd = frsq(rs[ai * 4 + m] * (1.0f / D) + EPS); float s = 0.f;
+#pragma unroll
+                    for (int bj = 0; bj < 2; ++bj)
+#pragma unroll
+                        for (int n = 0; n < 2; ++n) { const size_t o = (size_t)(ai * HALF + m * 16) * D + bj * HALF + n * 16; f32x4 xn = acc[ai][bj][m][n];
+                            if (PLE) { const f32x4 a = xn * rstd; const u32x2 w = ev[mm][bj][n];
+                                xn[0] = xv[mm][bj][n][0] + sigmoidf_(a[0]) * bf_lo(w.x); xn[1] = xv[mm][bj][n][1] + sigmoidf_(a[1]) * bf_hi(w.x); xn[2] = xv[mm][bj][n][2] + sigmoidf_(a[2]) * bf_lo(w.y); xn[3] = xv[mm][bj][n][3] + sigmoidf_(a[3]) * bf_hi(w.y); }
+                            *(f32x4*)(xo + o) = xn;
+                            u32x2 wb; wb.x = cvt_pk_bf16(xn[0], xn[1]); wb.y = cvt_pk_bf16(xn[2], xn[3]); *(u32x2*)(xbp + o) = wb;
+                            s += (xn[0] * xn[0] + xn[1] * xn[1]) + (xn[2] * xn[2] + xn[3] * xn[3]); }
+                    s += __shfl_xor(s, 16); s += __shfl_xor(s, 32); sacc[ai * 4 + m] = s; } }
 #pragma unroll
         for (int j = 0; j < 2; ++j) { const float v = fq == 0 ? sacc[4 * j] : fq == 1 ? sacc[4 * j + 1] : fq == 2 ? sacc[4 * j + 2] : sacc[4 * j + 3];
             __hip_atomic_fetch_add(ss_out + row0 + j * HALF + fq * 16, v, __ATOMIC_RELAXED, __HIP_MEMORY_SCOPE_AGENT); }
@@ -242,14 +286,7 @@
     Unit cur, nxt; int ui = 0;
     if (!S.next(0, cur)) return;
     f32x4 acc[2][2][4][2];
-#pragma unroll
-    for (int a = 0; a < 2; ++a)
-#pragma unroll
-        for (int b = 0; b < 2; ++b)
-#pragma unroll
-            for (int m = 0; m < 4; ++m)
-#pragma unroll
-                for (int n = 0; n < 2; ++n) acc[a][b][m][n] = (f32x4){0.f, 0.f, 0.f, 0.f};
+    E.init(acc, cur, wr, wc, fr, fq);
     bf16x8 At[4][2], B0[2][2], B1[2][2];
     const char* cA = (const char*)g.A + (size_t)cur.pm * tstep; const char* cB = (const char*)g.Bt + (size_t)cur.pn * tstep;
     S.a_ready(cur);
@@ -306,14 +343,7 @@
         if constexpr (ALIGN_EPI) { if (wr == 0) PG8_BAR; }
         if constexpr (!Epi::AFTER_DRAIN) { E(acc, cur, wr, wc, fr, fq); S.done(cur); }
         if (!has_next) break;
-#pragma unroll
-        for (int a = 0; a < 2; ++a)
-#pragma unroll
-            for (int b = 0; b < 2; ++b)
-#pragma unroll
-                for (int m = 0; m < 4; ++m)
-#pragma unroll
-                    for (int n = 0; n < 2; ++n) acc[a][b][m][n] = (f32x4){0.f, 0.f, 0.f, 0.f};
+        E.init(acc, nxt, wr, wc, fr, fq);
         cur = nxt; cA = nA; cB = nB; ++ui;
         if constexpr (ALIGN_EPI) { if (wr == 1) PG8_BAR; }
     }
@@ -354,12 +384,14 @@
     OPAQUE(tid);
     const int lane = tid & 63, w = UNIFORM(tid >> 6), l16 = lane & 15, q4 = lane >> 4, kp = tid & 63, tg = w;
     f32x4 S[8];
-#pragma unroll
-    for (int kb = 0; kb < 8; ++kb)
-#pragma unroll
-        for (int r = 0; r < 4; ++r) S[kb][r] = s_init ? s_init[(size_t)(16 * kb + 4 * q4 + r) * HD + 16 * w + l16] : 0.f;
+    { int so = (4 * q4) * HD + 16 * w + l16;
+#pragma unroll
+      for (int kb = 0; kb < 8; ++kb) {
+#pragma unroll
+        for (int r = 0; r < 4; ++r) S[kb][r] = s_init ? s_init[so + r * HD] : 0.f;
+        so += 16 * HD; OPAQUE(so); } }
     unsigned pq[8], pg[8], pv[8];
-    const size_t colq = (size_t)h * HD + 2 * kp;
+    const size_t colq = (size_t)h * HD + 2 * kp, colo = (size_t)h * HD + 16 * (tid & 7);
 #pragma unroll
     for (int i = 0; i < 8; ++i) { const size_t o = (size_t)(rowbase + 8 * tg + i) * D + colq; pg[i] = *(const unsigned*)(zg + o); pv[i] = *(const unsigned*)(zv + o); if (FULL) pq[i] = *(const unsigned*)(zq + o); }
     float gs0 = 0.f, gs1 = 0.f;
@@ -393,8 +425,11 @@
             gs0 += T0; gs1 += T1; }
         if (c + 1 < nchunks) {
 #pragma unroll
-            for (int i = 0; i < 8; ++i) { const size_t o = (size_t)(rowbase + (c + 1) * CH + 8 * tg + i) * D + colq; pg[i] = *(const unsigned*)(zg + o); pv[i] = *(const unsigned*)(zv + o); if (FULL) pq[i] = *(const unsigned*)(zq + o); } }
+            for (int i = 0; i < 8; ++i) { const size_t o = (size_t)(rowbase + (c + 1) * CH + 8 * tg + i) * D + colq; pg[i] = *(const unsigned*)(zg + o); pv[i] = *(const unsigned*)(zv + o); if (FULL) pq[i] = *(const unsigned*)(zq + o); }
+        }
         BLOCK_SYNC();
+        u32x4 cgt[2];
+        if (FULL) { const bf16_t* gp = zgate + (size_t)(rowbase + c * CH + (tid >> 3)) * D + colo; cgt[0] = *(const u32x4*)gp; cgt[1] = *(const u32x4*)(gp + 8); }
         if (FULL) { const int tb = w & 3;
 #pragma unroll
             for (int sbi = 0; sbi < 2; ++sbi) { const int sb = 2 * (w >> 2) + sbi;
@@ -443,21 +478,28 @@
                 for (int r = 0; r < 4; ++r) { float sq = o[tb][r] * o[tb][r]; sq += SHFL_XOR(sq, 1); sq += SHFL_XOR(sq, 2); sq += SHFL_XOR(sq, 4); sq += SHFL_XOR(sq, 8);
                     if (l16 == 0) *(LAS float*)(lds + HG_OSQ + ((16 * tb + 4 * q4 + r) * 8 + w) * 4) = sq; }
             BLOCK_SYNC();
-            const int col = h * HD + 16 * w + l16; const float gv = gout[col];
-#pragma unroll
-            for (int tb = 0; tb < 4; ++tb)
+            { const float gv = gout[h * HD + 16 * w + l16];
+#pragma unroll
+              for (int tb = 0; tb < 4; ++tb)
 #pragma unroll
                 for (int r = 0; r < 4; ++r) { const int t = 16 * tb + 4 * q4 + r; const f32x4 s0 = *(const LAS f32x4*)(lds + HG_OSQ + t * 32), s1 = *(const LAS f32x4*)(lds + HG_OSQ + t * 32 + 16);
-                    const float tot = ((s0[0] + s0[1]) + (s0[2] + s0[3])) + ((s1[0] + s1[1]) + (s1[2] + s1[3])); const float rstd = frsq(tot * (1.0f / HD) + EPS);
-                    const size_t oo = (size_t)(rowbase + c * CH + t) * D + col;
-                    ob[oo] = (bf16_t)(pk2(o[tb][r] * rstd * gv * bf2f(zgate[oo]), 0.f) & 0xffffu); }
-        }
-    }
-    if (s_out) {
-#pragma unroll
-        for (int kb = 0; kb < 8; ++kb)
-#pragma unroll
-            for (int r = 0; r < 4; ++r) s_out[(size_t)(16 * kb + 4 * q4 + r) * HD + 16 * w + l16] = S[kb][r]; }
+                    const float tot = ((s0[0] + s0[1]) + (s0[2] + s0[3])) + ((s1[0] + s1[1]) + (s1[2] + s1[3]));
+                    *(LAS float*)(lds + HG_QM + (t * 132 + 16 * w + l16) * 4) = o[tb][r] * frsq(tot * (1.0f / HD) + EPS) * gv; } }
+            BLOCK_SYNC();
+            { const int t = tid >> 3, c0 = 16 * (tid & 7); const LAS float* src = (const LAS float*)(lds + HG_QM) + t * 132 + c0;
+              const f32x4 a0 = *(const LAS f32x4*)src, a1 = *(const LAS f32x4*)(src + 4), a2 = *(const LAS f32x4*)(src + 8), a3 = *(const LAS f32x4*)(src + 12);
+              u32x4 w0, w1;
+              w0.x = pk2(a0[0] * bf_lo(cgt[0].x), a0[1] * bf_hi(cgt[0].x)); w0.y = pk2(a0[2] * bf_lo(cgt[0].y), a0[3] * bf_hi(cgt[0].y)); w0.z = pk2(a1[0] * bf_lo(cgt[0].z), a1[1] * bf_hi(cgt[0].z)); w0.w = pk2(a1[2] * bf_lo(cgt[0].w), a1[3] * bf_hi(cgt[0].w));
+              w1.x = pk2(a2[0] * bf_lo(cgt[1].x), a2[1] * bf_hi(cgt[1].x)); w1.y = pk2(a2[2] * bf_lo(cgt[1].y), a2[3] * bf_hi(cgt[1].y)); w1.z = pk2(a3[0] * bf_lo(cgt[1].z), a3[1] * bf_hi(cgt[1].z)); w1.w = pk2(a3[2] * bf_lo(cgt[1].w), a3[3] * bf_hi(cgt[1].w));
+              bf16_t* op = ob + (size_t)(rowbase + c * CH + t) * D + colo; *(u32x4*)op = w0; *(u32x4*)(op + 8) = w1; }
+        }
+    }
+    if (s_out) { int so = (4 * q4) * HD + 16 * w + l16; OPAQUE(so);
+#pragma unroll
+        for (int kb = 0; kb < 8; ++kb) {
+#pragma unroll
+            for (int r = 0; r < 4; ++r) s_out[so + r * HD] = S[kb][r];
+            so += 16 * HD; OPAQUE(so); } }
     if (gseg_out && tg == 0) { gseg_out[2 * kp] = gs0; gseg_out[2 * kp + 1] = gs1; }
     BLOCK_SYNC();
 }
@@ -592,9 +634,12 @@
     if (active) {
 #pragma unroll
         for (int qb = 0; qb < 2; ++qb) { float l = lrun[qb]; l += SHFL_XOR(l, 16); l += SHFL_XOR(l, 32); const float inv = 1.0f / l; const size_t ro = (size_t)(32 * w + 16 * qb + l16) * D;
-#pragma unroll
-            for (int db = 0; db < 8; ++db) { const u32x2 gt = *(const u32x2*)(gate + ro + 16 * db + 4 * q4); const f32x4 ov = Oa[qb][db] * inv;
-                *(u32x2*)(O + ro + 16 * db + 4 * q4) = (u32x2){pk2(ov[0] * bf_lo(gt.x), ov[1] * bf_hi(gt.x)), pk2(ov[2] * bf_lo(gt.y), ov[3] * bf_hi(gt.y))}; } }
+            u32x2 gt[8];
+#pragma unroll
+            for (int db = 0; db < 8; ++db) gt[db] = *(const u32x2*)(gate + ro + 16 * db + 4 * q4);
+#pragma unroll
+            for (int db = 0; db < 8; ++db) { const f32x4 ov = Oa[qb][db] * inv;
+                *(u32x2*)(O + ro + 16 * db + 4 * q4) = (u32x2){pk2(ov[0] * bf_lo(gt[db].x), ov[1] * bf_hi(gt[db].x)), pk2(ov[2] * bf_lo(gt[db].y), ov[3] * bf_hi(gt[db].y))}; } }
     }
     BLOCK_SYNC();
 }
@@ -693,6 +738,10 @@
 #define SITES 0xFFFF
 #endif
 #define SITE(k) ((SITES >> (k)) & 1)
+#ifndef PROBE_SITES
+#define PROBE_SITES 0
+#endif
+#define NREP(k) (((PROBE_SITES >> (k)) & 1) ? 2 : 1)
 struct Args { const float* in[23]; float* out; unsigned char* ws; int ph_lo, ph_hi; };
 constexpr int N_PHASES = 26;
 __host__ __device__ constexpr bool phase_nonempty(int p) { return !(p == 15 || p == 20 || p == 21); }
@@ -769,6 +818,7 @@
 #define SSTART ((float*)(wsb + WS_SSTART))
 #define out (args.out)
     if (SITE(10) && IN(0)) { SITE_FRAME();
+        for (int rep = 0; rep < NREP(10); ++rep) {
         LAS float* scr = (LAS float*)(lds + wave * 16384);
         constexpr int I_AIN = 32 * 256, I_SQ = 32 * 64, I_KV = 32 * 128, I_PIN = 4 * 64;
         constexpr int NITEMS = 2 * I_AIN + 2 * I_SQ + 3 * I_KV + 2 * I_SQ + 4 * I_PIN + 4 * I_SQ;
@@ -796,6 +846,7 @@
             { const f32x4 a = *(const f32x4*)(cache_k + e), bb = *(const f32x4*)(cache_k + e + 4); *(u32x4*)(KS + d) = (u32x4){pk2(a[0], a[1]), pk2(a[2], a[3]), pk2(bb[0], bb[1]), pk2(bb[2], bb[3])}; }
             { const f32x4 a = *(const f32x4*)(cache_v + e), bb = *(const f32x4*)(cache_v + e + 4); *(u32x4*)(VS + d) = (u32x4){pk2(a[0], a[1]), pk2(a[2], a[3]), pk2(bb[0], bb[1]), pk2(bb[2], bb[3])}; } }
         for (int c = gtid; c < D; c += GT) { lbv[c] = 0.f; lbv[D + c] = 1.0f / (1.0f + expf(lb_logits[c] - lb_logits[D + c])); }
+        }
         SEAM(0);
     }
 
@@ -803,23 +854,23 @@
     for (int L = 0; L < 4; ++L) {
         const int pb = 1 + 6 * L; const bool isA = L < 2; const int j = L - 2;
         if (IN(pb)) { SITE_FRAME();
-            if (SITE(0) && isA) { pg8::Gemm g{XB, W_AIN + (size_t)L * 4 * D * D, M, 4 * D, D}; pg8::StaticOrder S; S.init(M, 4 * D, G, bx);
+            if (SITE(0) && isA) for (int rep = 0; rep < NREP(0); ++rep) { pg8::Gemm g{XB, W_AIN + (size_t)L * 4 * D * D, M, 4 * D, D}; pg8::StaticOrder S; S.init(M, 4 * D, G, bx);
                 pg8::EpiAin E{ss + (size_t)(2 * L) * M, lbv + L * D, ZQ, ZG, ZV, ZGATE};
                 pg8::gemm_phase<pg8::EpiAin, pg8::StaticOrder, true, true>(lds, g, S, E, wave0);
-            } else if (SITE(1) && !isA) { const int N = (j == 0) ? NKVQ : 2 * D; pg8::Gemm g{XB, j == 0 ? W_KVQ : W_BIN1, M, N, D}; pg8::StaticOrder S; S.init(M, N, G, bx);
+            } else if (SITE(1) && !isA) for (int rep = 0; rep < NREP(1); ++rep) { const int N = (j == 0) ? NKVQ : 2 * D; pg8::Gemm g{XB, j == 0 ? W_KVQ : W_BIN1, M, N, D}; pg8::StaticOrder S; S.init(M, N, G, bx);
                 pg8::EpiBin E{ss + (size_t)(2 * L) * M, j == 0 ? 0 : 2, KP, VP, KS, VS, ZQ, ZGATE, out, LF, b_f};
                 pg8::gemm_phase<pg8::EpiBin, pg8::StaticOrder, true, true>(lds, g, S, E, wave0); }
-            if (SITE(2)) { int kple = DPLE; asm volatile("" : "+s"(kple));
+            if (SITE(2)) for (int rep = 0; rep < NREP(2); ++rep) { int kple = DPLE; asm volatile("" : "+s"(kple));
               pg8::Gemm g{PB + (size_t)L * M * DPLE, W_PIN + (size_t)L * D * DPLE, M, D, kple}; pg8::StaticOrder S; S.init(M, D, G, bx);
               pg8::EpiBf16 E{EB, D};
               pg8::gemm_phase<pg8::EpiBf16, pg8::StaticOrder, true, true>(lds, g, S, E, wave0); }
             SEAM(pb);
         }
         if (IN(pb + 1) && phase_nonempty(pb + 1)) { SITE_FRAME();
-            if (SITE(3) && isA) {
+            if (SITE(3) && isA) for (int rep = 0; rep < NREP(3); ++rep) {
                 for (int u = vcu; u < 32 * (NSEG - 1); u += G) { const int stream = u / (NSEG - 1), seg = u % (NSEG - 1), b = stream >> 4, h = stream & 15;
                     hgrn_unit<false>(lds, tid, nullptr, ZG, ZV, nullptr, nullptr, nullptr, b * TP + seg * (SEGC * CH), SEGC, h, nullptr, LSEG + ((size_t)(stream * NSEG + seg) << 14), gseg + (size_t)(stream * NSEG + seg) * HD); }
-            } else if (SITE(4) && !isA) {
+            } else if (SITE(4) && !isA) for (int rep = 0; rep < NREP(4); ++rep) {
                 for (int u = vcu; u < 512 + 256; u += G) {
                     if (u < 512) { const int bh = u >> 4, c = u & 15, b = bh >> 4, h = bh & 15; knorm_unit(tid, KP + ((size_t)b * TP + c * 1024) * D + h * HD, 1024, (unsigned*)(wsb + WS_CTL) + CW_KMAX + bh); }
                     else { const int v = u - 512, b = v >> 4, h = v & 15; knorm_unit(tid, KS + (size_t)b * LKS * D + h * HD, LKS, (unsigned*)(wsb + WS_CTL) + CW_KMAX + 32 + v); } }
@@ -829,16 +880,16 @@
             }
             SEAM(pb + 1);
         }
-        if (SITE(5) && IN(pb + 2) && phase_nonempty(pb + 2)) { SITE_FRAME(); hgrn_scan(gtid, GT, LSEG, gseg, SSTART); SEAM(pb + 2); }
+        if (SITE(5) && IN(pb + 2) && phase_nonempty(pb + 2)) { SITE_FRAME(); for (int rep = 0; rep < NREP(5); ++rep) hgrn_scan(gtid, GT, LSEG, gseg, SSTART); SEAM(pb + 2); }
         if (IN(pb + 3)) { SITE_FRAME();
-            if (SITE(6) && isA) {
+            if (SITE(6) && isA) for (int rep = 0; rep < NREP(6); ++rep) {
                 for (int u = vcu; u < 32 * NSEG + NBS * H; u += G) {
                     if (u < 32 * NSEG) { const int stream = u / NSEG, seg = u % NSEG, b = stream >> 4, h = stream & 15;
                         hgrn_unit<true>(lds, tid, ZQ, ZG, ZV, ZGATE, g_out_a + L * D, OB, b * TP + seg * (SEGC * CH), SEGC, h, seg ? SSTART + ((size_t)(stream * NSEG + seg) << 14) : nullptr,
                                         seg == NSEG - 1 ? out + O_STP + ((size_t)(L * NBP * H + stream) << 14) : nullptr, nullptr); }
                     else { const int v = u - 32 * NSEG, b = v >> 4, h = v & 15;
                         hgrn_unit<true>(lds, tid, ZQ, ZG, ZV, ZGATE, g_out_a + L * D, OB, MP + b * TS, 1, h, state_hgrn + ((size_t)(L * NBS * H + v) << 14), out + O_STS + ((size_t)(L * NBS * H + v) << 14), nullptr); } }
-            } else if (SITE(7) && !isA) {
+            } else if (SITE(7) && !isA) for (int rep = 0; rep < NREP(7); ++rep) {
                 const float* kmx = (const float*)(wsb + WS_CTL) + CW_KMAX;
                 for (int u = vcu; u < 2048 + 256; u += G) {
                     if (u < 2048) { const int bh = u >> 6, qb = u & 63, b = bh >> 4, h = bh & 15; const size_t co = (size_t)h * HD, r0 = (size_t)b * TP + 256 * qb;
```
